# Optimization experiments

Measured on AMD Instinct MI355X. Metric: run time of the kernel, lower is better.

The kernel has to match this reference:

```python
"""Hybrid decoder layer: a macaron pair of half-step SwiGLU FFNs around a Griffin-style
gated parallel merge of two causal token mixers sharing one normalised input and one
combined input projection:
  (A) LongNet-style dilated sliding-window attention, three head groups with
      (window, dilation) = (128,1), (512,4), (2048,16), partial rotary (first quarter of
      each head, theta 500000), group outputs merged by their softmax denominators;
  (B) RWKV-7 time mixing (token shift, data-dependent decay, in-context learning rate,
      vector-valued delta-rule state update, per-head group norm, bonus term, output gate).
Each branch is projected to D_MODEL, multiplied by a per-channel sigmoid gate computed
from the normalised input, summed, and passed through one output projection.

Input  x: (BATCH, SEQ, D_MODEL) float32 residual stream (all other inputs are weights).
Output  : (BATCH, SEQ, D_MODEL), after DEPTH layers and a final RMSNorm.
"""
import jax
import jax.numpy as jnp
from jax import lax

D_MODEL = 1024
BATCH = 8
SEQ = 8192
DEPTH = 1

NORM_EPS = 1e-6
D_FF = 2816

ATTN_HEAD_DIM = 64
ATTN_HEADS_PER_GROUP = 4
ATTN_GROUPS = ((128, 1), (512, 4), (2048, 16))
N_ATTN_GROUPS = 3
ATTN_WIDTH = N_ATTN_GROUPS * ATTN_HEADS_PER_GROUP * ATTN_HEAD_DIM
ATTN_OUT_WIDTH = ATTN_HEADS_PER_GROUP * ATTN_HEAD_DIM
ROPE_THETA = 500000.0
ROPE_DIM = ATTN_HEAD_DIM // 4

RWKV_HEAD_DIM = 64
RWKV_WIDTH = D_MODEL
RWKV_HEADS = RWKV_WIDTH // RWKV_HEAD_DIM
DECAY_LORA = 64
ICLR_LORA = 64
GATE_LORA = 160
RWKV_GN_EPS = 64e-5
RWKV_STREAM = 3 * RWKV_WIDTH + DECAY_LORA + ICLR_LORA + GATE_LORA

IN_COLS = 3 * ATTN_WIDTH + RWKV_STREAM + 2 * D_MODEL


def rms_norm(x, gain):
    xf = x.astype(jnp.float32)
    y = xf * lax.rsqrt(jnp.mean(xf * xf, axis=-1, keepdims=True) + NORM_EPS)
    return (y * gain.astype(jnp.float32)).astype(x.dtype)


def swiglu(h, w_gate, w_up, w_down):
    return (jax.nn.silu(h @ w_gate) * (h @ w_up)) @ w_down


def partial_rope(x, positions):
    half = ROPE_DIM // 2
    inv_freq = jnp.power(ROPE_THETA, -jnp.arange(half, dtype=jnp.float32) * (2.0 / ROPE_DIM))
    ang = positions.astype(jnp.float32)[:, None] * inv_freq[None, :]
    cos = jnp.cos(ang)[None, :, None, :]
    sin = jnp.sin(ang)[None, :, None, :]
    xr = x[..., :ROPE_DIM].astype(jnp.float32)
    x1, x2 = xr[..., :half], xr[..., half:]
    rot = jnp.concatenate([x1 * cos - x2 * sin, x2 * cos + x1 * sin], axis=-1).astype(x.dtype)
    return jnp.concatenate([rot, x[..., ROPE_DIM:]], axis=-1)


def dilated_group(q, k, v, window, dilation):
    '''Causal dilated sliding window: query t attends t, t-d, ..., t-window.
    q, k, v: (B, S, H, Dh). Keys are gathered by stride: the sequence is split into
    `dilation` residue classes, each a subsequence where the pattern is a plain band of
    n = window // dilation previous elements plus self, swept in banded query blocks of n.
    Returns unnormalised output (B,S,H,Dh), row max (B,S,H), denominator (B,S,H), float32.'''
    B, S, H, Dh = q.shape
    n = window // dilation
    L = S // dilation
    nb = -(-L // n)
    Lp = nb * n

    def to_sub(t):
        t = t.reshape(B, L, dilation, H, Dh).transpose(0, 2, 3, 1, 4)
        t = jnp.pad(t, ((0, 0), (0, 0), (0, 0), (0, Lp - L), (0, 0)))
        return t.reshape(B, dilation, H, nb, n, Dh)

    def with_prev(t):
        prev = jnp.pad(t, ((0, 0), (0, 0), (0, 0), (1, 0), (0, 0), (0, 0)))[:, :, :, :-1]
        return jnp.concatenate([prev, t], axis=4)

    def from_sub(t):
        t = t.reshape(B, dilation, H, Lp, t.shape[-1])[:, :, :, :L]
        return t.transpose(0, 3, 1, 2, 4).reshape(B, S, H, t.shape[-1])

    qb = to_sub(q)
    kw = with_prev(to_sub(k))
    vw = with_prev(to_sub(v))
    s = jnp.einsum('brhiqd,brhikd->brhiqk', qb, kw, preferred_element_type=jnp.float32)
    qi = jnp.arange(n)[:, None]
    ki = jnp.arange(2 * n)[None, :]
    rel = qi + n - ki
    band = (rel >= 0) & (rel <= n)
    blk = jnp.arange(nb)[:, None, None]
    valid = band[None] & ((blk > 0) | (ki[None] >= n))
    s = jnp.where(valid, s, -jnp.inf)
    m = jnp.max(s, axis=-1)
    p = jnp.exp(s - m[..., None])
    l = jnp.sum(p, axis=-1)
    acc = jnp.einsum('brhiqk,brhikd->brhiqd', p, vw.astype(jnp.float32))
    return from_sub(acc), from_sub(m[..., None])[..., 0], from_sub(l[..., None])[..., 0]


def dilated_attention(qkv, positions):
    B, S, _ = qkv.shape
    G, Hg, Dh = N_ATTN_GROUPS, ATTN_HEADS_PER_GROUP, ATTN_HEAD_DIM
    q, k, v = jnp.split(qkv, 3, axis=-1)
    q = partial_rope(q.reshape(B, S, G * Hg, Dh), positions) * (Dh ** -0.5)
    k = partial_rope(k.reshape(B, S, G * Hg, Dh), positions)
    v = v.reshape(B, S, G * Hg, Dh)
    accs, ms, ls = [], [], []
    for g, (window, dilation) in enumerate(ATTN_GROUPS):
        sl = slice(g * Hg, (g + 1) * Hg)
        acc, m, l = dilated_group(q[:, :, sl], k[:, :, sl], v[:, :, sl], window, dilation)
        accs.append(acc)
        ms.append(m)
        ls.append(l)
    m_all = jnp.stack(ms)
    c = jnp.exp(m_all - jnp.max(m_all, axis=0))
    num = jnp.sum(c[..., None] * jnp.stack(accs), axis=0)
    den = jnp.sum(c * jnp.stack(ls), axis=0)
    out = (num / den[..., None]).astype(qkv.dtype)
    return out.reshape(B, S, Hg * Dh)


def token_shift(z, mu):
    prev = jnp.pad(z, ((0, 0), (1, 0), (0, 0)))[:, :-1]
    return z + (prev - z) * mu


def wkv7_scan(r, w, k, v, a, b):
    '''RWKV-7 recurrence per head, state S (B,H,Nv,Nk):
    S_t = S_{t-1} diag(w_t) + (S_{t-1} a_t) b_t^T + v_t k_t^T ;  y_t = S_t r_t.
    Inputs (B,S,H,N) float32; returns (B,S,H,N).'''
    B, S, H, N = r.shape

    def step(state, inp):
        r_t, w_t, k_t, v_t, a_t, b_t = inp
        sa = jnp.einsum('bhvk,bhk->bhv', state, a_t)
        state = (state * w_t[:, :, None, :] + sa[..., None] * b_t[:, :, None, :]
                 + v_t[..., None] * k_t[:, :, None, :])
        return state, jnp.einsum('bhvk,bhk->bhv', state, r_t)

    xs = tuple(jnp.moveaxis(t.astype(jnp.float32), 1, 0) for t in (r, w, k, v, a, b))
    _, ys = lax.scan(step, jnp.zeros((B, H, N, N), jnp.float32), xs)
    return jnp.moveaxis(ys, 0, 1)


def rwkv7_time_mix(z, w0, w2, a0, a2, g2, k_k, k_a, r_k, ln_w, ln_b, w_out):
    B, S, _ = z.shape
    RW, H, N = RWKV_WIDTH, RWKV_HEADS, RWKV_HEAD_DIM
    o1, o2, o3 = RW, 2 * RW, 3 * RW
    o4, o5 = o3 + DECAY_LORA, o3 + DECAY_LORA + ICLR_LORA
    r, k, v = z[..., :o1], z[..., o1:o2], z[..., o2:o3]
    zw, za, zg = z[..., o3:o4], z[..., o4:o5], z[..., o5:]
    logw = -jax.nn.softplus(-(w0 + jnp.tanh(zw) @ w2)) - 0.5
    decay = jnp.exp(-jnp.exp(logw.astype(jnp.float32)))
    a = jax.nn.sigmoid(a0 + za @ a2)
    g = jax.nn.sigmoid(zg) @ g2
    kk = (k * k_k).astype(jnp.float32).reshape(B, S, H, N)
    kk = kk / jnp.maximum(jnp.sqrt(jnp.sum(kk * kk, axis=-1, keepdims=True)), 1e-12)
    k = k * (1.0 + (a - 1.0) * k_a)
    rh = r.reshape(B, S, H, N).astype(jnp.float32)
    kh = k.reshape(B, S, H, N).astype(jnp.float32)
    vh = v.reshape(B, S, H, N).astype(jnp.float32)
    ah = a.reshape(B, S, H, N).astype(jnp.float32)
    y = wkv7_scan(rh, decay.reshape(B, S, H, N), kh, vh, -kk, kk * ah)
    mu = jnp.mean(y, axis=-1, keepdims=True)
    var = jnp.mean(jnp.square(y - mu), axis=-1, keepdims=True)
    yn = ((y - mu) * lax.rsqrt(var + RWKV_GN_EPS)).reshape(B, S, RW)
    yn = yn * ln_w.astype(jnp.float32) + ln_b.astype(jnp.float32)
    bonus = (jnp.sum(rh * kh * r_k.astype(jnp.float32), axis=-1, keepdims=True) * vh).reshape(B, S, RW)
    return ((yn + bonus) * g.astype(jnp.float32)).astype(z.dtype) @ w_out


def hybrid_mixer(h, positions, w_in, gate_bias, attn_w_up, rwkv_mu, rwkv_w0, rwkv_w2, rwkv_a0,
                 rwkv_a2, rwkv_g2, rwkv_k_k, rwkv_k_a, rwkv_r_k, rwkv_ln_w, rwkv_ln_b,
                 rwkv_w_out, w_o):
    proj = h @ w_in
    aw, rs = 3 * ATTN_WIDTH, RWKV_STREAM
    gates = jax.nn.sigmoid(proj[..., aw + rs:] + gate_bias)
    y_attn = dilated_attention(proj[..., :aw], positions) @ attn_w_up
    y_rwkv = rwkv7_time_mix(token_shift(proj[..., aw:aw + rs], rwkv_mu), rwkv_w0, rwkv_w2,
                            rwkv_a0, rwkv_a2, rwkv_g2, rwkv_k_k, rwkv_k_a, rwkv_r_k,
                            rwkv_ln_w, rwkv_ln_b, rwkv_w_out)
    merged = gates[..., :D_MODEL] * y_attn + gates[..., D_MODEL:] * y_rwkv
    return merged @ w_o


def setup_inputs(seed: int = 0) -> dict:
    key = jax.random.key(seed)
    ks = iter(jax.random.split(key, 40))
    f32 = jnp.float32

    def nrm(shape, scale):
        return jax.random.normal(next(ks), shape, f32) * scale

    def gain(shape):
        return 1.0 + 0.05 * jax.random.normal(next(ks), shape, f32)

    L, D, F = DEPTH, D_MODEL, D_FF
    RW, H, N = RWKV_WIDTH, RWKV_HEADS, RWKV_HEAD_DIM
    return {
        'x': nrm((BATCH, SEQ, D), 1.0),
        'ffn1_norm': gain((L, D)),
        'ffn1_w_gate': nrm((L, D, F), D ** -0.5),
        'ffn1_w_up': nrm((L, D, F), D ** -0.5),
        'ffn1_w_down': nrm((L, F, D), F ** -0.5),
        'mix_norm': gain((L, D)),
        'w_in': nrm((L, D, IN_COLS), D ** -0.5),
        'gate_bias': nrm((L, 2 * D), 0.1),
        'attn_w_up': nrm((L, ATTN_OUT_WIDTH, D), ATTN_OUT_WIDTH ** -0.5),
        'rwkv_mu': jax.random.uniform(next(ks), (L, RWKV_STREAM), f32),
        'rwkv_w0': jax.random.uniform(next(ks), (L, RW), f32, -6.0, -1.0),
        'rwkv_w2': nrm((L, DECAY_LORA, RW), 0.1 * DECAY_LORA ** -0.5),
        'rwkv_a0': nrm((L, RW), 0.1),
        'rwkv_a2': nrm((L, ICLR_LORA, RW), 0.1 * ICLR_LORA ** -0.5),
        'rwkv_g2': nrm((L, GATE_LORA, RW), GATE_LORA ** -0.5),
        'rwkv_k_k': 0.85 + 0.05 * jax.random.normal(next(ks), (L, RW), f32),
        'rwkv_k_a': gain((L, RW)),
        'rwkv_r_k': nrm((L, H, N), 0.1),
        'rwkv_ln_w': gain((L, RW)),
        'rwkv_ln_b': nrm((L, RW), 0.02),
        'rwkv_w_out': nrm((L, RW, D), RW ** -0.5),
        'w_o': nrm((L, D, D), D ** -0.5),
        'ffn2_norm': gain((L, D)),
        'ffn2_w_gate': nrm((L, D, F), D ** -0.5),
        'ffn2_w_up': nrm((L, D, F), D ** -0.5),
        'ffn2_w_down': nrm((L, F, D), F ** -0.5),
        'final_norm': gain((D,)),
    }


def reference(x, ffn1_norm, ffn1_w_gate, ffn1_w_up, ffn1_w_down, mix_norm, w_in, gate_bias,
              attn_w_up, rwkv_mu, rwkv_w0, rwkv_w2, rwkv_a0, rwkv_a2, rwkv_g2, rwkv_k_k,
              rwkv_k_a, rwkv_r_k, rwkv_ln_w, rwkv_ln_b, rwkv_w_out, w_o, ffn2_norm,
              ffn2_w_gate, ffn2_w_up, ffn2_w_down, final_norm):
    positions = jnp.arange(x.shape[1], dtype=jnp.int32)
    for layer in range(DEPTH):
        x = x + 0.5 * swiglu(rms_norm(x, ffn1_norm[layer]), ffn1_w_gate[layer],
                             ffn1_w_up[layer], ffn1_w_down[layer])
        x = x + hybrid_mixer(rms_norm(x, mix_norm[layer]), positions, w_in[layer],
                             gate_bias[layer], attn_w_up[layer], rwkv_mu[layer],
                             rwkv_w0[layer], rwkv_w2[layer], rwkv_a0[layer], rwkv_a2[layer],
                             rwkv_g2[layer], rwkv_k_k[layer], rwkv_k_a[layer],
                             rwkv_r_k[layer], rwkv_ln_w[layer], rwkv_ln_b[layer],
                             rwkv_w_out[layer], w_o[layer])
        x = x + 0.5 * swiglu(rms_norm(x, ffn2_norm[layer]), ffn2_w_gate[layer],
                             ffn2_w_up[layer], ffn2_w_down[layer])
    return rms_norm(x, final_norm)
```

## Files before the change

### kernel.hip

```cpp
#include <hip/hip_runtime.h>
#include <hip/hip_cooperative_groups.h>
#include <cstdio>
#include <cstdint>
namespace cg = cooperative_groups;

#ifndef MK_MULTI
#define MK_MULTI 0
#endif
#ifndef ATT_REP
#define ATT_REP 1
#endif
#ifndef PROBE_MASK
#define PROBE_MASK 0u
#endif

namespace pg8 {
#define PG8_LAS __attribute__((address_space(3)))
typedef unsigned short bf16_t;
typedef short bf16x8 __attribute__((ext_vector_type(8)));
typedef float f32x4 __attribute__((ext_vector_type(4)));
typedef unsigned u32x4 __attribute__((ext_vector_type(4)));
constexpr int BM = 256, BK = 64, HALF = 128, HTB = HALF * BK * 2, STAGE_BYTES = 8 * HTB, NXCD = 8, WGM = 8;

__host__ __device__ __forceinline__ int lds_byte(int r, int c) { const int st = (r >> 4) * 2 + (c >> 5), rr = r & 15, cc = c & 31, ob = rr * 64 + cc * 2; return st * 1024 + (ob ^ (((ob >> 9) & 1) << 5)); }
__host__ __device__ __forceinline__ void stage_rc(int b, int& R, int& C) { const int st = b / 1024, sb = b % 1024, swz = sb ^ (((sb >> 9) & 1) << 5); R = (st >> 1) * 16 + swz / 64; C = (st & 1) * 32 + (swz % 64) / 2; }
__host__ __device__ __forceinline__ int perm32(int rho) { const int n = rho >> 4, i = rho & 15; return 8 * (i >> 2) + 4 * n + (i & 3); }

struct Unit { int pm, pn; };
struct Gemm { const bf16_t* A; const bf16_t* Bt; int M, N, K, lda, ldb; };

struct StaticOrder {
    int nM, nN, nwg, G, c;
    __host__ __device__ void init(int M, int N, int G_, int c_) { nM = M / BM; nN = N / BM; nwg = nM * nN; G = G_; c = c_; }
    __host__ __device__ bool next(int i, Unit& u) const {
        const long L = (long)i * G + c; if (L >= nwg) return false;
        int wgid = (int)L; { const int q = nwg / NXCD, r = nwg % NXCD, xcd = wgid % NXCD, off = wgid / NXCD; wgid = (xcd < r ? xcd * (q + 1) : r * (q + 1) + (xcd - r) * q) + off; }
        const int nig = WGM * nN, gid = wgid / nig, fm = gid * WGM, gsz = (nM - fm) < WGM ? (nM - fm) : WGM;
        u.pm = fm + ((wgid % nig) % gsz); u.pn = (wgid % nig) / gsz; return true;
    }
};

__device__ __forceinline__ unsigned cvt_pk_bf16(float lo, float hi) { unsigned r; asm volatile("v_cvt_pk_bf16_f32 %0, %1, %2" : "=v"(r) : "v"(lo), "v"(hi)); return r; }

template <class Op> struct EpiOp {
    Op op;
    __device__ __forceinline__ void operator()(const f32x4 (&acc)[2][2][4][2], const Unit& u, int wr, int wc, int fr, int fq) const {
#pragma unroll
        for (int ai = 0; ai < 2; ++ai)
#pragma unroll
            for (int m = 0; m < 4; ++m) {
                const int row = u.pm * BM + ai * HALF + wr * 64 + m * 16 + fr;
                op(acc[ai][0][m][0], acc[ai][0][m][1], acc[ai][1][m][0], acc[ai][1][m][1], row, u.pn, wc, fq);
            }
    }
};

template <class Epi, class Sched>
__device__ __forceinline__ void gemm_phase(PG8_LAS unsigned char* lds, const Gemm g, const Sched& S, const Epi& E) {
    int tid_ = threadIdx.x; asm volatile("" : "+v"(tid_));
    const int tid = tid_, wid = __builtin_amdgcn_readfirstlane(tid >> 6), lane = tid & 63, wr = wid >> 2, wc = wid & 3, fr = lane & 15, fq = lane >> 4;
    const int K = g.K, nt = K / BK;
    unsigned voffA[2], voffB[2];
#pragma unroll
    for (int i = 0; i < 2; ++i) { int R, C; stage_rc(tid * 16 + i * 8192, R, C); const int Rb = (R & ~31) + perm32(R & 31);
        voffA[i] = (unsigned)(R * g.lda + C) * 2u; voffB[i] = (unsigned)(Rb * g.ldb + C) * 2u; }
    const size_t kstep = (size_t)(BK * 2);
    const size_t hstepA = (size_t)HALF * g.lda * 2, hstepB = (size_t)HALF * g.ldb * 2;
    const size_t tstepA = 2 * hstepA, tstepB = 2 * hstepB;
    const unsigned ldsw = (unsigned)wid * 1024u;
    const int aoff = lds_byte(wr * 64 + fr, fq * 8), boff = lds_byte(wc * 32 + fr, fq * 8);
#define PG8_SA(b, h) (((b) * 2 + (h)) * HTB)
#define PG8_SB(b, h) ((4 + (b) * 2 + (h)) * HTB)
#define PG8_STAGE(bufoff, gbase, voff) do { _Pragma("unroll") for (int _i = 0; _i < 2; ++_i) \
        __builtin_amdgcn_global_load_lds((const unsigned*)((const char*)(gbase) + (voff)[_i]), (PG8_LAS unsigned*)(lds + (bufoff) + ldsw + _i * 8192), 16, 0, 0); } while (0)
#define PG8_LDA(dst, b, h) do { _Pragma("unroll") for (int m = 0; m < 4; ++m) _Pragma("unroll") for (int k = 0; k < 2; ++k) dst[m][k] = *(const PG8_LAS bf16x8*)(lds + PG8_SA(b, h) + aoff + m * 2048 + k * 1024); } while (0)
#define PG8_LDB(dst, b, h) do { _Pragma("unroll") for (int n = 0; n < 2; ++n) _Pragma("unroll") for (int k = 0; k < 2; ++k) dst[n][k] = *(const PG8_LAS bf16x8*)(lds + PG8_SB(b, h) + boff + n * 2048 + k * 1024); } while (0)
#define PG8_MMA(ai, bj, At, Bt) do { __builtin_amdgcn_s_setprio(1); _Pragma("unroll") for (int m = 0; m < 4; ++m) _Pragma("unroll") for (int n = 0; n < 2; ++n) _Pragma("unroll") for (int k = 0; k < 2; ++k) \
        acc[ai][bj][m][n] = __builtin_amdgcn_mfma_f32_16x16x32_bf16(Bt[n][k], At[m][k], acc[ai][bj][m][n], 0, 0, 0); __builtin_amdgcn_s_setprio(0); } while (0)
#define PG8_WAIT_V(n) asm volatile("s_waitcnt vmcnt(" #n ")" ::: "memory")
#define PG8_WAIT_L(n) asm volatile("s_waitcnt lgkmcnt(" #n ")" ::: "memory")
#define PG8_BAR __builtin_amdgcn_s_barrier()
#define PG8_SCHED __builtin_amdgcn_sched_barrier(0)
    Unit cur, nxt; int ui = 0;
    if (!S.next(0, cur)) return;
    f32x4 acc[2][2][4][2];
#pragma unroll
    for (int a = 0; a < 2; ++a)
#pragma unroll
        for (int b = 0; b < 2; ++b)
#pragma unroll
            for (int m = 0; m < 4; ++m)
#pragma unroll
                for (int n = 0; n < 2; ++n) acc[a][b][m][n] = (f32x4){0.f, 0.f, 0.f, 0.f};
    bf16x8 At[4][2], B0[2][2], B1[2][2];
    const char* cA = (const char*)g.A + (size_t)cur.pm * tstepA; const char* cB = (const char*)g.Bt + (size_t)cur.pn * tstepB;
    PG8_STAGE(PG8_SB(0, 0), cB, voffB); PG8_STAGE(PG8_SB(0, 1), cB + hstepB, voffB); PG8_STAGE(PG8_SA(0, 0), cA, voffA); PG8_STAGE(PG8_SA(0, 1), cA + hstepA, voffA);
    if (wr == 1) PG8_BAR;
    PG8_WAIT_V(2); PG8_BAR;
    PG8_STAGE(PG8_SB(1, 0), cB + kstep, voffB); PG8_STAGE(PG8_SA(1, 0), cA + kstep, voffA); PG8_STAGE(PG8_SB(1, 1), cB + hstepB + kstep, voffB);
    PG8_WAIT_V(6); PG8_BAR;
    for (;;) {
        const bool has_next = S.next(ui + 1, nxt);
        const char* nA = has_next ? (const char*)g.A + (size_t)nxt.pm * tstepA : cA; const char* nB = has_next ? (const char*)g.Bt + (size_t)nxt.pn * tstepB : cB;
        for (int t = 0; t < nt; t += 2) {
            const bool last = (t == nt - 2);
            const char* a1 = cA + (size_t)(t + 1) * kstep;
            const char* a2 = last ? nA : cA + (size_t)(t + 2) * kstep; const char* b2 = last ? nB : cB + (size_t)(t + 2) * kstep;
            const char* a3 = a2 + kstep; const char* b3 = b2 + kstep;
            PG8_LDB(B0, 0, 0); PG8_LDB(B1, 0, 1); PG8_SCHED; PG8_LDA(At, 0, 0); PG8_STAGE(PG8_SA(1, 1), a1 + hstepA, voffA);
            PG8_WAIT_V(8); PG8_WAIT_L(0); PG8_BAR; PG8_MMA(0, 0, At, B0); PG8_MMA(0, 1, At, B1); PG8_BAR; PG8_SCHED;
            PG8_LDA(At, 0, 1); PG8_STAGE(PG8_SB(0, 0), b2, voffB); PG8_STAGE(PG8_SB(0, 1), b2 + hstepB, voffB); PG8_STAGE(PG8_SA(0, 0), a2, voffA);
            PG8_WAIT_V(8); PG8_WAIT_L(0); PG8_BAR; PG8_MMA(1, 0, At, B0); PG8_MMA(1, 1, At, B1); PG8_BAR; PG8_SCHED;
            PG8_LDB(B0, 1, 0); PG8_LDB(B1, 1, 1); PG8_SCHED; PG8_LDA(At, 1, 0); PG8_STAGE(PG8_SA(0, 1), a2 + hstepA, voffA);
            PG8_WAIT_V(8); PG8_WAIT_L(0); PG8_BAR; PG8_MMA(0, 0, At, B0); PG8_MMA(0, 1, At, B1); PG8_BAR; PG8_SCHED;
            PG8_LDA(At, 1, 1); PG8_STAGE(PG8_SB(1, 0), b3, voffB); PG8_STAGE(PG8_SB(1, 1), b3 + hstepB, voffB); PG8_STAGE(PG8_SA(1, 0), a3, voffA);
            PG8_WAIT_V(8); PG8_WAIT_L(0); PG8_BAR; PG8_MMA(1, 0, At, B0); PG8_MMA(1, 1, At, B1); PG8_BAR; PG8_SCHED;
        }
        if (wr == 0) PG8_BAR;
        E(acc, cur, wr, wc, fr, fq);
        if (!has_next) break;
#pragma unroll
        for (int a = 0; a < 2; ++a)
#pragma unroll
            for (int b = 0; b < 2; ++b)
#pragma unroll
                for (int m = 0; m < 4; ++m)
#pragma unroll
                    for (int n = 0; n < 2; ++n) acc[a][b][m][n] = (f32x4){0.f, 0.f, 0.f, 0.f};
        cur = nxt; cA = nA; cB = nB; ++ui;
        if (wr == 1) PG8_BAR;
    }
    PG8_WAIT_V(0);
    PG8_BAR;
#undef PG8_SA
#undef PG8_SB
#undef PG8_STAGE
#undef PG8_LDA
#undef PG8_LDB
#undef PG8_MMA
#undef PG8_WAIT_V
#undef PG8_WAIT_L
#undef PG8_BAR
#undef PG8_SCHED
}
}

using pg8::bf16_t; using pg8::f32x4; using pg8::u32x4; using pg8::bf16x8;
typedef unsigned u32x2 __attribute__((ext_vector_type(2)));
#define LAS __attribute__((address_space(3)))

constexpr int BATCH = 8, SEQ = 8192, D = 1024, FF = 2816, M = BATCH * SEQ;
constexpr int AW = 768, RS = 3360, INC = 7712;
constexpr int LAW = 384;
constexpr int NWAVES = 8, NT = 512;
constexpr float NORM_EPS = 1e-6f, GN_EPS = 64e-5f;

constexpr size_t MiB = 1u << 20;
constexpr size_t WS_WGU1 = 1 * MiB;
constexpr size_t WS_WD1 = WS_WGU1 + 11 * MiB;
constexpr size_t WS_WGU2 = WS_WD1 + 5 * MiB + MiB / 2;
constexpr size_t WS_WD2 = WS_WGU2 + 11 * MiB;
constexpr size_t WS_WIN = WS_WD2 + 5 * MiB + MiB / 2;
constexpr size_t WS_WUP = WS_WIN + 15 * MiB + MiB / 2;
constexpr size_t WS_WOUT = WS_WUP + MiB / 2;
constexpr size_t WS_WO = WS_WOUT + 2 * MiB;
constexpr size_t WS_LW = WS_WO + 2 * MiB;
constexpr size_t WS_LA2 = WS_LW + MiB / 4;
constexpr size_t WS_LG = WS_LA2 + MiB / 4;
constexpr size_t WS_ROPE = WS_LG + MiB / 2;
static_assert(WS_ROPE + MiB / 2 <= 56 * MiB, "weights region");
constexpr size_t WS_LA = 56 * MiB;
constexpr size_t WS_HALO = 104 * MiB;
constexpr size_t WS_HALOLA = 110 * MiB;
constexpr size_t WS_BC = 111 * MiB;
constexpr size_t WS_LSE = 115 * MiB;
constexpr size_t WS_BRKR = 118 * MiB;
constexpr size_t CH = 128 * MiB;
constexpr size_t WS_C0 = 128 * MiB;
#define WS_C(i) (WS_C0 + (size_t)(i) * CH)
constexpr size_t WS_END = 1024 * MiB;
constexpr int LDS_BYTES = 147456;

__device__ __forceinline__ float bf2f(unsigned short h) { return __uint_as_float(((unsigned)h) << 16); }
__device__ __forceinline__ float bflo(unsigned w) { return __uint_as_float(w << 16); }
__device__ __forceinline__ float bfhi(unsigned w) { return __uint_as_float(w & 0xffff0000u); }
__device__ __forceinline__ unsigned pk2(float lo, float hi) { return pg8::cvt_pk_bf16(lo, hi); }
__device__ __forceinline__ void unpack8(const u32x4 w, float (&f)[8]) { f[0] = bflo(w.x); f[1] = bfhi(w.x); f[2] = bflo(w.y); f[3] = bfhi(w.y); f[4] = bflo(w.z); f[5] = bfhi(w.z); f[6] = bflo(w.w); f[7] = bfhi(w.w); }
__device__ __forceinline__ u32x4 pack8(const float (&f)[8]) { u32x4 w; w.x = pk2(f[0], f[1]); w.y = pk2(f[2], f[3]); w.z = pk2(f[4], f[5]); w.w = pk2(f[6], f[7]); return w; }
__device__ __forceinline__ float sigm(float x) { return __builtin_amdgcn_rcpf(1.f + __expf(-x)); }
__device__ __forceinline__ float wave_sum(float v) {
#pragma unroll
    for (int o = 1; o < 64; o <<= 1) v += __shfl_xor(v, o);
    return v;
}

struct OpGateUp {
    bf16_t* H;
    __device__ __forceinline__ void operator()(const f32x4 g0, const f32x4 g1, const f32x4 u0, const f32x4 u1, int row, int pn, int wc, int fq) const {
        const int col = pn * 128 + wc * 32 + 8 * fq; float o[8];
#pragma unroll
        for (int i = 0; i < 4; ++i) { o[i] = g0[i] * sigm(g0[i]) * u0[i]; o[4 + i] = g1[i] * sigm(g1[i]) * u1[i]; }
        *(u32x4*)(H + (size_t)row * FF + col) = pack8(o);
    }
};
struct OpStoreBf16 {
    bf16_t* O; int ld; float scale;
    __device__ __forceinline__ void operator()(const f32x4 a0, const f32x4 a1, const f32x4 b0, const f32x4 b1, int row, int pn, int wc, int fq) const {
        const int col = pn * 256 + wc * 32 + 8 * fq; float o[8];
#pragma unroll
        for (int i = 0; i < 4; ++i) { o[i] = a0[i] * scale; o[4 + i] = a1[i] * scale; }
        *(u32x4*)(O + (size_t)row * ld + col) = pack8(o);
#pragma unroll
        for (int i = 0; i < 4; ++i) { o[i] = b0[i] * scale; o[4 + i] = b1[i] * scale; }
        *(u32x4*)(O + (size_t)row * ld + col + 128) = pack8(o);
    }
};
struct OpRes {
    const float* base; const bf16_t* dlt; float* out; float scale;
    __device__ __forceinline__ void half(const f32x4 a0, const f32x4 a1, size_t off) const {
        f32x4 r0 = a0 * scale, r1 = a1 * scale;
        if (base) { r0 += *(const f32x4*)(base + off); r1 += *(const f32x4*)(base + off + 4); }
        if (dlt) { float d[8]; unpack8(*(const u32x4*)(dlt + off), d); r0 += (f32x4){d[0], d[1], d[2], d[3]}; r1 += (f32x4){d[4], d[5], d[6], d[7]}; }
        *(f32x4*)(out + off) = r0; *(f32x4*)(out + off + 4) = r1;
    }
    __device__ __forceinline__ void operator()(const f32x4 a0, const f32x4 a1, const f32x4 b0, const f32x4 b1, int row, int pn, int wc, int fq) const {
        const size_t off = (size_t)row * D + pn * 256 + wc * 32 + 8 * fq;
        half(a0, a1, off); half(b0, b1, off + 128);
    }
};
struct OpAttnQKV {
    bf16_t* q; bf16_t* k; bf16_t* v; const float* rope;
    __device__ __forceinline__ void half(const f32x4 a0, const f32x4 a1, bf16_t* dst, int row, int wc, int fq, int which) const {
        float o[8];
#pragma unroll
        for (int i = 0; i < 4; ++i) { o[i] = a0[i]; o[4 + i] = a1[i]; }
        if (which < 2 && (wc & 1) == 0) {
            float p[8];
#pragma unroll
            for (int i = 0; i < 8; ++i) p[i] = __shfl_xor(o[i], 16);
            if (fq < 2) {
                const float* cs = rope + (size_t)(row & (SEQ - 1)) * 16;
                const f32x4 c0 = *(const f32x4*)(cs), c1 = *(const f32x4*)(cs + 4), s0 = *(const f32x4*)(cs + 8), s1 = *(const f32x4*)(cs + 12);
                const float sg = fq == 0 ? -1.f : 1.f;
#pragma unroll
                for (int i = 0; i < 4; ++i) { o[i] = o[i] * c0[i] + sg * p[i] * s0[i]; o[4 + i] = o[4 + i] * c1[i] + sg * p[4 + i] * s1[i]; }
            }
        }
        if (which == 0) {
#pragma unroll
            for (int i = 0; i < 8; ++i) o[i] *= 0.125f;
        }
        *(u32x4*)dst = pack8(o);
    }
    __device__ __forceinline__ void operator()(const f32x4 a0, const f32x4 a1, const f32x4 b0, const f32x4 b1, int row, int pn, int wc, int fq) const {
        const int which = pn / 3, col = (pn - which * 3) * 256 + wc * 32 + 8 * fq;
        bf16_t* base = q + (size_t)which * (CH / 2) + (size_t)row * AW + col;
        half(a0, a1, base, row, wc, fq, which); half(b0, b1, base + 128, row, wc, fq, which);
    }
};
struct OpRwkvZ {
    bf16_t* r; bf16_t* k; bf16_t* v; bf16_t* la; bf16_t* halo; bf16_t* halola;
    __device__ __forceinline__ void operator()(const f32x4 a0, const f32x4 a1, const f32x4 b0, const f32x4 b1, int row, int pn, int wc, int fq) const {
        float o0[8], o1[8];
#pragma unroll
        for (int i = 0; i < 4; ++i) { o0[i] = a0[i]; o0[4 + i] = a1[i]; o1[i] = b0[i]; o1[4 + i] = b1[i]; }
        const u32x4 w0 = pack8(o0), w1 = pack8(o1);
        const bool hrow = (row & 63) == 63;
        if (pn < 12) {
            const int s = pn >> 2, col = (pn & 3) * 256 + wc * 32 + 8 * fq;
            bf16_t* dst = r + (size_t)s * (CH / 2) + (size_t)row * D + col;
            *(u32x4*)dst = w0; *(u32x4*)(dst + 128) = w1;
            if (hrow) { bf16_t* h = halo + (size_t)(row >> 6) * 3072 + s * 1024 + col; *(u32x4*)h = w0; *(u32x4*)(h + 128) = w1; }
        } else {
            const int col = (pn - 12) * 256 + wc * 32 + 8 * fq;
            if (col < 288) { *(u32x4*)(la + (size_t)row * LAW + col) = w0; if (hrow) *(u32x4*)(halola + (size_t)(row >> 6) * LAW + col) = w0; }
            if (col + 128 < 288) { *(u32x4*)(la + (size_t)row * LAW + col + 128) = w1; if (hrow) *(u32x4*)(halola + (size_t)(row >> 6) * LAW + col + 128) = w1; }
        }
    }
};
struct OpGates {
    bf16_t* ga; bf16_t* gr; const float* bias;
    __device__ __forceinline__ void operator()(const f32x4 a0, const f32x4 a1, const f32x4 b0, const f32x4 b1, int row, int pn, int wc, int fq) const {
        const int s = pn >> 2, col = (pn & 3) * 256 + wc * 32 + 8 * fq; const float* bp = bias + s * 1024 + col;
        bf16_t* dst = ga + (size_t)s * (CH / 2) + (size_t)row * D + col; float o[8];
        { const f32x4 c0 = *(const f32x4*)bp, c1 = *(const f32x4*)(bp + 4);
#pragma unroll
          for (int i = 0; i < 4; ++i) { o[i] = sigm(a0[i] + c0[i]); o[4 + i] = sigm(a1[i] + c1[i]); }
          *(u32x4*)dst = pack8(o); }
        { const f32x4 c0 = *(const f32x4*)(bp + 128), c1 = *(const f32x4*)(bp + 132);
#pragma unroll
          for (int i = 0; i < 4; ++i) { o[i] = sigm(b0[i] + c0[i]); o[4 + i] = sigm(b1[i] + c1[i]); }
          *(u32x4*)(dst + 128) = pack8(o); }
    }
};
template <int MODE> struct OpLora {
    bf16_t* O; const float* p0;
    __device__ __forceinline__ float f(float x) const { const float s = sigm(x); return MODE == 0 ? 1.f - __expf(-0.60653065971f * s) : s; }
    __device__ __forceinline__ void operator()(const f32x4 a0, const f32x4 a1, const f32x4 b0, const f32x4 b1, int row, int pn, int wc, int fq) const {
        const int col = pn * 256 + wc * 32 + 8 * fq; const float* bp = p0 + col; bf16_t* dst = O + (size_t)row * D + col; float o[8];
        { const f32x4 c0 = *(const f32x4*)bp, c1 = *(const f32x4*)(bp + 4);
#pragma unroll
          for (int i = 0; i < 4; ++i) { o[i] = f(a0[i] + c0[i]); o[4 + i] = f(a1[i] + c1[i]); }
          *(u32x4*)dst = pack8(o); }
        { const f32x4 c0 = *(const f32x4*)(bp + 128), c1 = *(const f32x4*)(bp + 132);
#pragma unroll
          for (int i = 0; i < 4; ++i) { o[i] = f(b0[i] + c0[i]); o[4 + i] = f(b1[i] + c1[i]); }
          *(u32x4*)(dst + 128) = pack8(o); }
    }
};
struct OpMerge {
    const bf16_t* ga; const bf16_t* ya; const bf16_t* gr; bf16_t* out;
    __device__ __forceinline__ void half(const f32x4 a0, const f32x4 a1, size_t off) const {
        float A[8], Y[8], R[8], o[8]; unpack8(*(const u32x4*)(ga + off), A); unpack8(*(const u32x4*)(ya + off), Y); unpack8(*(const u32x4*)(gr + off), R);
#pragma unroll
        for (int i = 0; i < 4; ++i) { o[i] = A[i] * Y[i] + R[i] * a0[i]; o[4 + i] = A[4 + i] * Y[4 + i] + R[4 + i] * a1[i]; }
        *(u32x4*)(out + off) = pack8(o);
    }
    __device__ __forceinline__ void operator()(const f32x4 a0, const f32x4 a1, const f32x4 b0, const f32x4 b1, int row, int pn, int wc, int fq) const {
        const size_t off = (size_t)row * D + pn * 256 + wc * 32 + 8 * fq;
        half(a0, a1, off); half(b0, b1, off + 128);
    }
};

struct Args {
    const float* in[27]; float* out; unsigned char* ws; int ph_lo, ph_hi;
};
enum { I_X = 0, I_F1N, I_F1G, I_F1U, I_F1D, I_MN, I_WIN, I_GB, I_AUP, I_MU, I_W0, I_W2, I_A0, I_A2, I_G2, I_KK, I_KA, I_RK, I_LNW, I_LNB, I_WOUT, I_WO, I_F2N, I_F2G, I_F2U, I_F2D, I_FN };

__device__ __forceinline__ void tr_job(const float* W0, const float* W1, int ldw, int Ksrc, bf16_t* WT, int ldt, int nrows, int mode, int coff, int climit,
                                       float* scr, int gw, int NGW, int lane) {
    const int nblk = nrows / 32, nitems = (ldt / 64) * nblk;
    for (int it = gw; it < nitems; it += NGW) {
        const int kb = it / nblk, nb = it % nblk, k0 = 64 * kb;
        const float* W = W0; int col0; bool valid = true;
        if (mode == 0) { col0 = coff + 32 * nb; valid = col0 < climit; }
        else { const int tile = nb >> 3, j0 = (nb & 7) * 32; W = j0 < 128 ? W0 : W1; col0 = tile * 128 + (j0 & 127); }
#pragma unroll 8
        for (int i = 0; i < 32; ++i) { const int kk = 2 * i + (lane >> 5), k = k0 + kk;
            scr[kk * 33 + (lane & 31)] = (valid && k < Ksrc) ? W[(size_t)k * ldw + col0 + (lane & 31)] : 0.f; }
        __builtin_amdgcn_s_waitcnt(0); asm volatile("" ::: "memory");
        const int c = lane & 7;
#pragma unroll
        for (int j = 0; j < 4; ++j) { const int n = (lane >> 3) + 8 * j; const float* s = scr + (8 * c) * 33 + n;
            u32x4 o; o.x = pk2(s[0 * 33], s[1 * 33]); o.y = pk2(s[2 * 33], s[3 * 33]); o.z = pk2(s[4 * 33], s[5 * 33]); o.w = pk2(s[6 * 33], s[7 * 33]);
            *(u32x4*)(WT + (size_t)(32 * nb + n) * ldt + k0 + 8 * c) = o; }
        __builtin_amdgcn_s_waitcnt(0); asm volatile("" ::: "memory");
    }
}
__device__ __forceinline__ void norm_row(const float* xrow, const bf16_t* drow, const float* gain, bf16_t* orow, float* frow, int lane) {
    f32x4 v[4]; float s = 0.f;
#pragma unroll
    for (int j = 0; j < 4; ++j) {
        v[j] = *((const f32x4*)xrow + lane + 64 * j);
        if (drow) { const u32x2 w = *((const u32x2*)drow + lane + 64 * j); v[j] += (f32x4){bflo(w.x), bfhi(w.x), bflo(w.y), bfhi(w.y)}; }
        s += (v[j].x * v[j].x + v[j].y * v[j].y) + (v[j].z * v[j].z + v[j].w * v[j].w);
    }
    const float inv = rsqrtf(wave_sum(s) * (1.f / D) + NORM_EPS);
#pragma unroll
    for (int j = 0; j < 4; ++j) {
        const f32x4 gn = *((const f32x4*)gain + lane + 64 * j); const f32x4 o = v[j] * inv * gn;
        if (orow) { u32x2 w; w.x = pk2(o.x, o.y); w.y = pk2(o.z, o.w); *((u32x2*)orow + lane + 64 * j) = w; }
        else *((f32x4*)frow + lane + 64 * j) = o;
    }
}

__device__ __forceinline__ void attn_phase(unsigned char* lds, const bf16_t* Q, const bf16_t* K, const bf16_t* V, bf16_t* Og, float* lse, int G, int bid) {
    bf16_t* Ks = (bf16_t*)lds;
    bf16_t* Vt = (bf16_t*)(lds + 36864);
    int tid_ = threadIdx.x; asm volatile("" : "+v"(tid_));
    const int tid = tid_, w = tid >> 6, lane = tid & 63, fr = lane & 15, fq = lane >> 4;
    for (int u_ = bid; u_ < ATT_REP * BATCH * 12 * 64; u_ += G) {
        const int u = u_ % (BATCH * 12 * 64); const int rb = u & 63, bh = u >> 6, h = bh % 12, b = bh / 12, g = h >> 2, hg = h & 3;
        const int dsh = 2 * g, d = 1 << dsh, nb = 64 >> dsh, r = rb / nb, i = rb % nb;
        const size_t brow = (size_t)b * SEQ;
        __syncthreads();
#pragma unroll
        for (int c = 0; c < 4; ++c) {
            const int p = tid + 512 * c, key = p >> 3, seg = p & 7; const int l = 128 * (i - 1) + key;
            u32x4 val = (u32x4){0u, 0u, 0u, 0u};
            if (l >= 0) val = *(const u32x4*)(K + (brow + (size_t)l * d + r) * AW + h * 64 + seg * 8);
            *(u32x4*)(Ks + key * 72 + seg * 8) = val;
        }
#pragma unroll
        for (int c = 0; c < 4; ++c) {
            const int p = tid + 512 * c, seg = p >> 8, key = p & 255; const int l = 128 * (i - 1) + key;
            u32x4 val = (u32x4){0u, 0u, 0u, 0u};
            if (l >= 0) val = *(const u32x4*)(V + (brow + (size_t)l * d + r) * AW + h * 64 + seg * 8);
            bf16_t* vp = Vt + (seg * 8) * 264 + key;
            vp[0 * 264] = (bf16_t)(val.x & 0xffffu); vp[1 * 264] = (bf16_t)(val.x >> 16); vp[2 * 264] = (bf16_t)(val.y & 0xffffu); vp[3 * 264] = (bf16_t)(val.y >> 16);
            vp[4 * 264] = (bf16_t)(val.z & 0xffffu); vp[5 * 264] = (bf16_t)(val.z >> 16); vp[6 * 264] = (bf16_t)(val.w & 0xffffu); vp[7 * 264] = (bf16_t)(val.w >> 16);
        }
        const size_t rowq = brow + (size_t)(128 * i + 16 * w + fr) * d + r;
        bf16x8 qf[2];
#pragma unroll
        for (int ks = 0; ks < 2; ++ks) qf[ks] = *(const bf16x8*)(Q + rowq * AW + h * 64 + ks * 32 + fq * 8);
        __syncthreads();
        f32x4 s[10];
#pragma unroll
        for (int tt = 0; tt < 10; ++tt) {
            const int T = w + tt, Tc = T < 16 ? T : 15;
            const bf16x8 k0 = *(const bf16x8*)(Ks + (16 * Tc + fr) * 72 + fq * 8), k1 = *(const bf16x8*)(Ks + (16 * Tc + fr) * 72 + 32 + fq * 8);
            f32x4 a = (f32x4){0.f, 0.f, 0.f, 0.f};
            a = __builtin_amdgcn_mfma_f32_16x16x32_bf16(k0, qf[0], a, 0, 0, 0);
            a = __builtin_amdgcn_mfma_f32_16x16x32_bf16(k1, qf[1], a, 0, 0, 0);
            s[tt] = a;
        }
        const int qi = 16 * w + fr; float mx = -INFINITY;
#pragma unroll
        for (int tt = 0; tt < 10; ++tt)
#pragma unroll
            for (int e = 0; e < 4; ++e) {
                const int ki = 16 * (w + tt) + 4 * fq + e;
                const bool valid = (ki >= qi) && (ki <= qi + 128) && (ki < 256) && (i > 0 || ki >= 128);
                s[tt][e] = valid ? s[tt][e] : -INFINITY; mx = fmaxf(mx, s[tt][e]);
            }
        mx = fmaxf(mx, __shfl_xor(mx, 16)); mx = fmaxf(mx, __shfl_xor(mx, 32));
        float l = 0.f;
#pragma unroll
        for (int tt = 0; tt < 10; ++tt)
#pragma unroll
            for (int e = 0; e < 4; ++e) { const float p = __expf(s[tt][e] - mx); s[tt][e] = p; l += p; }
        l += __shfl_xor(l, 16); l += __shfl_xor(l, 32);
        f32x4 o[4];
#pragma unroll
        for (int dt = 0; dt < 4; ++dt) o[dt] = (f32x4){0.f, 0.f, 0.f, 0.f};
#pragma unroll
        for (int s2 = 0; s2 < 5; ++s2) {
            const int T0 = w + 2 * s2, T1 = T0 + 1, T0c = T0 < 16 ? T0 : 15, T1c = T1 < 16 ? T1 : 15;
            union { bf16x8 v; unsigned u[4]; } pf;
            pf.u[0] = pk2(s[2 * s2][0], s[2 * s2][1]); pf.u[1] = pk2(s[2 * s2][2], s[2 * s2][3]);
            pf.u[2] = pk2(s[2 * s2 + 1][0], s[2 * s2 + 1][1]); pf.u[3] = pk2(s[2 * s2 + 1][2], s[2 * s2 + 1][3]);
#pragma unroll
            for (int dt = 0; dt < 4; ++dt) {
                union { bf16x8 v; u32x2 h[2]; } vf;
                vf.h[0] = *(const u32x2*)(Vt + (16 * dt + fr) * 264 + 16 * T0c + 4 * fq);
                vf.h[1] = *(const u32x2*)(Vt + (16 * dt + fr) * 264 + 16 * T1c + 4 * fq);
                o[dt] = __builtin_amdgcn_mfma_f32_16x16x32_bf16(vf.v, pf.v, o[dt], 0, 0, 0);
            }
        }
        const float il = 1.f / l;
        bf16_t* op = Og + ((size_t)g * M + rowq) * 256 + hg * 64 + 4 * fq;
#pragma unroll
        for (int dt = 0; dt < 4; ++dt) { u32x2 wv; wv.x = pk2(o[dt][0] * il, o[dt][1] * il); wv.y = pk2(o[dt][2] * il, o[dt][3] * il); *(u32x2*)(op + 16 * dt) = wv; }
        if (fq == 0) lse[((size_t)g * M + rowq) * 4 + hg] = mx + __logf(l);
    }
    __syncthreads();
}

template <int CTRL> __device__ __forceinline__ float dpp_f(float x) { return __builtin_bit_cast(float, __builtin_amdgcn_update_dpp(0, __builtin_bit_cast(int, x), CTRL, 0xf, 0xf, true)); }
__device__ __forceinline__ float row16_sum(float x) { x += dpp_f<0x128>(x); x += dpp_f<0x124>(x); x += dpp_f<0x122>(x); x += dpp_f<0x121>(x); return x; }
constexpr int TC = 32;
constexpr int SC_BUF = TC * 5 * 64 * 4;
constexpr int SC_V = TC * 32 * 4;
typedef float f32x2 __attribute__((ext_vector_type(2)));
struct ScanOps { f32x4 a, wr, w, b, k; f32x2 bk; float va, vb; };
__device__ __forceinline__ void scan_phase(unsigned char* lds, const bf16_t* Rr, const bf16_t* Wm, const bf16_t* Kp, const bf16_t* Vv, const bf16_t* Kk, const bf16_t* Bb, const float* BRKR, bf16_t* Y, int G, int bid) {
    int tid_ = threadIdx.x; asm volatile("" : "+v"(tid_));
    const int tid = tid_, w = __builtin_amdgcn_readfirstlane(tid >> 6), lane = tid & 63, kq = lane & 15, rw = lane >> 4;
    float* const kb0 = (float*)lds; float* const vb0 = (float*)(lds + 2 * SC_BUF); float* const yb0 = (float*)(lds + 2 * SC_BUF + 2 * SC_V);
    float* const bb0 = (float*)(lds + 2 * SC_BUF + 4 * SC_V);
#define KB(bi) (kb0 + (bi) * (SC_BUF / 4))
#define VB(bi) (vb0 + (bi) * (SC_V / 4))
#define YB(bi) (yb0 + (bi) * (SC_V / 4))
#define BB(bi) (bb0 + (bi) * (TC * 2))
    constexpr int NCH = SEQ / TC;
    for (int u = bid; u < BATCH * 16 * 2; u += G) {
        const int half = u & 1, h = (u >> 1) & 15, b = u >> 5;
        const size_t row0 = (size_t)b * SEQ;
        __syncthreads();
        if (w >= 4) {
            const int ht = tid - 256, st = ht >> 3, sg = ht & 7;
            const size_t goff = (row0 + st) * D + h * 64 + sg * 8;
            const int lo = st * 320 + sg * 8;
            const bool hv = ht < 128, hb = ht >= 128 && ht < 160;
            const bf16_t* pv = Vv + (row0 + (ht >> 2)) * D + h * 64 + half * 32 + (ht & 3) * 8; const int lov = (ht >> 2) * 32 + (ht & 3) * 8;
            const float* pb = BRKR + ((row0 + (ht & 31)) * 16 + h) * 2; const int lob = (ht & 31) * 2;
            bf16_t* yo = Y + (row0 + (ht >> 2)) * D + h * 64 + half * 32 + (ht & 3) * 8;
            struct HReg { u32x4 g0, g1, g2, g3, g4, g5; u32x2 g6; };
            HReg P, Q; P.g5 = (u32x4){0u, 0u, 0u, 0u}; P.g6 = (u32x2){0u, 0u}; Q.g5 = P.g5; Q.g6 = P.g6;
#define SC_ISSUE(X, c) do { const size_t o_ = (size_t)(c) * TC * D; X.g0 = *(const u32x4*)(Rr + goff + o_); X.g1 = *(const u32x4*)(Wm + goff + o_); X.g2 = *(const u32x4*)(Bb + goff + o_); \
                X.g3 = *(const u32x4*)(Kp + goff + o_); X.g4 = *(const u32x4*)(Kk + goff + o_); if (hv) X.g5 = *(const u32x4*)(pv + o_); if (hb) X.g6 = *(const u32x2*)(pb + (size_t)(c) * TC * 32); } while (0)
#define SC_ST8(dst, f) do { *(f32x4*)(dst) = (f32x4){f[0], f[1], f[2], f[3]}; *(f32x4*)((dst) + 4) = (f32x4){f[4], f[5], f[6], f[7]}; } while (0)
#define SC_COMMIT(X, bi) do { float fa_[8], fb_[8]; float* kb_ = KB(bi) + lo; \
                unpack8(X.g0, fa_); unpack8(X.g1, fb_); _Pragma("unroll") for (int i_ = 0; i_ < 8; ++i_) { fb_[i_] = 1.f - fb_[i_]; fa_[i_] *= fb_[i_]; } SC_ST8(kb_ + 64, fa_); SC_ST8(kb_ + 128, fb_); \
                unpack8(X.g2, fa_); SC_ST8(kb_ + 192, fa_); unpack8(X.g3, fa_); SC_ST8(kb_ + 256, fa_); \
                unpack8(X.g4, fa_); _Pragma("unroll") for (int i_ = 0; i_ < 8; ++i_) fa_[i_] = -fa_[i_]; SC_ST8(kb_, fa_); \
                if (hv) { unpack8(X.g5, fa_); float* d_ = VB(bi) + lov; SC_ST8(d_, fa_); } \
                if (hb) { *(f32x2*)(BB(bi) + lob) = (f32x2){__uint_as_float(X.g6.x), __uint_as_float(X.g6.y)}; } } while (0)
#define SC_YOUT(c) do { if (hv) { const float* yp_ = YB((c) & 1) + lov; const f32x4 y0_ = *(const f32x4*)yp_, y1_ = *(const f32x4*)(yp_ + 4); \
                u32x4 o_; o_.x = pk2(y0_.x, y0_.y); o_.y = pk2(y0_.z, y0_.w); o_.z = pk2(y1_.x, y1_.y); o_.w = pk2(y1_.z, y1_.w); *(u32x4*)(yo + (size_t)(c) * TC * D) = o_; } } while (0)
            SC_ISSUE(P, 0); SC_ISSUE(Q, 1); SC_COMMIT(P, 0);
            __syncthreads();
            for (int c = 0; c < NCH; c += 2) {
                if (c + 2 < NCH) SC_ISSUE(P, c + 2);
                if (c > 0) SC_YOUT(c - 1);
                SC_COMMIT(Q, 1);
                __syncthreads();
                if (c + 3 < NCH) SC_ISSUE(Q, c + 3);
                SC_YOUT(c);
                if (c + 2 < NCH) SC_COMMIT(P, 0);
                __syncthreads();
            }
            SC_YOUT(NCH - 1);
        } else {
            const int rowA = w * 8 + rw;
            __syncthreads();
            f32x2 A0 = (f32x2){0.f, 0.f}, A1 = A0, B0 = A0, B1 = A0;
            for (int c = 0; c < NCH; ++c) {
                const int bi = c & 1;
                const float* kbp = KB(bi) + kq * 4; const float* vbp = VB(bi) + rowA; const float* bbp = BB(bi); float* ybp = YB(bi) + rowA;
#define SC_LOAD(dst, t) do { const float* q_ = kbp + (t) * 320; dst.a = *(const f32x4*)q_; dst.wr = *(const f32x4*)(q_ + 64); dst.w = *(const f32x4*)(q_ + 128); dst.b = *(const f32x4*)(q_ + 192); dst.k = *(const f32x4*)(q_ + 256); \
                dst.va = vbp[(t) * 32]; dst.vb = vbp[(t) * 32 + 4]; dst.bk = *(const f32x2*)(bbp + (t) * 2); } while (0)
                ScanOps cur, nxt; SC_LOAD(cur, 0);
                float yrA = 0.f, yrB = 0.f;
#pragma unroll
                for (int t = 0; t < TC; ++t) {
                    if (t + 1 < TC) SC_LOAD(nxt, t + 1);
                    const f32x2 a0 = (f32x2){cur.a.x, cur.a.y}, a1 = (f32x2){cur.a.z, cur.a.w}, q0 = (f32x2){cur.wr.x, cur.wr.y}, q1 = (f32x2){cur.wr.z, cur.wr.w};
                    f32x2 paA = A0 * a0, paB = B0 * a0, pyA = A0 * q0, pyB = B0 * q0;
                    paA = __builtin_elementwise_fma(A1, a1, paA); paB = __builtin_elementwise_fma(B1, a1, paB);
                    pyA = __builtin_elementwise_fma(A1, q1, pyA); pyB = __builtin_elementwise_fma(B1, q1, pyB);
                    float saA = paA.x + paA.y, saB = paB.x + paB.y, ysA = pyA.x + pyA.y, ysB = pyB.x + pyB.y;
                    saA += dpp_f<0x128>(saA); saB += dpp_f<0x128>(saB); ysA += dpp_f<0x128>(ysA); ysB += dpp_f<0x128>(ysB);
                    saA += dpp_f<0x124>(saA); saB += dpp_f<0x124>(saB); ysA += dpp_f<0x124>(ysA); ysB += dpp_f<0x124>(ysB);
                    saA += dpp_f<0x122>(saA); saB += dpp_f<0x122>(saB); ysA += dpp_f<0x122>(ysA); ysB += dpp_f<0x122>(ysB);
                    saA += dpp_f<0x121>(saA); saB += dpp_f<0x121>(saB); ysA += dpp_f<0x121>(ysA); ysB += dpp_f<0x121>(ysB);
                    const f32x2 k0 = (f32x2){cur.k.x, cur.k.y}, k1 = (f32x2){cur.k.z, cur.k.w}, b0 = (f32x2){cur.b.x, cur.b.y}, b1 = (f32x2){cur.b.z, cur.b.w};
                    const f32x2 w0 = (f32x2){cur.w.x, cur.w.y}, w1 = (f32x2){cur.w.z, cur.w.w};
                    const f32x2 sA2 = (f32x2){saA, saA}, sB2 = (f32x2){saB, saB}, vA2 = (f32x2){cur.va, cur.va}, vB2 = (f32x2){cur.vb, cur.vb};
                    f32x2 tA0 = k0 * vA2, tA1 = k1 * vA2, tB0 = k0 * vB2, tB1 = k1 * vB2;
                    tA0 = __builtin_elementwise_fma(b0, sA2, tA0); tA1 = __builtin_elementwise_fma(b1, sA2, tA1);
                    tB0 = __builtin_elementwise_fma(b0, sB2, tB0); tB1 = __builtin_elementwise_fma(b1, sB2, tB1);
                    A0 = __builtin_elementwise_fma(A0, w0, tA0); A1 = __builtin_elementwise_fma(A1, w1, tA1);
                    B0 = __builtin_elementwise_fma(B0, w0, tB0); B1 = __builtin_elementwise_fma(B1, w1, tB1);
                    const float yA = ysA + saA * cur.bk.x + cur.va * cur.bk.y, yB = ysB + saB * cur.bk.x + cur.vb * cur.bk.y;
                    yrA = (kq == (t & 15)) ? yA : yrA; yrB = (kq == (t & 15)) ? yB : yrB;
                    if ((t & 15) == 15) { ybp[(t - 15 + kq) * 32] = yrA; ybp[(t - 15 + kq) * 32 + 4] = yrB; }
                    cur = nxt;
                }
                __syncthreads();
            }
        }
    }
    __syncthreads();
}

#define RLX_AGENT __ATOMIC_RELAXED, __HIP_MEMORY_SCOPE_AGENT
#define XB_TMO      128
#define XB_XCNT(j)  (256  + 64 * (j))
#define XB_XSUB(j)  (1280 + 64 * (j))
#define XB_XGEN(j)  (2304 + 64 * (j))
#define XB_TOP      3328
#define XB_TOPGEN   3392
#define XCD_BAR_WORDS 3456
#define XB_SPIN_CAP (1u << 18)

__device__ __forceinline__ unsigned xb_ld(unsigned* p)              { return __hip_atomic_load(p, __ATOMIC_RELAXED, __HIP_MEMORY_SCOPE_AGENT); }
__device__ __forceinline__ unsigned xb_add(unsigned* p, unsigned v) { return __hip_atomic_fetch_add(p, v, __ATOMIC_RELAXED, __HIP_MEMORY_SCOPE_AGENT); }
__device__ __forceinline__ unsigned xb_xcc_id() { return (unsigned)__builtin_amdgcn_s_getreg((3 << 11) | 20) & 0xFu; }
#define XB_SPIN(cond, bar) do { unsigned _sp = 0; while (cond) { __builtin_amdgcn_s_sleep(1); \
    if ((++_sp & 255u) == 0u) { if (xb_ld(&(bar)[XB_TMO])) break; if (_sp > XB_SPIN_CAP) { atomicAdd(&(bar)[XB_TMO], 1u); break; } } } } while (0)

struct XcdBarrier {
    unsigned* bar; unsigned x;
    volatile LAS unsigned* st;
};

__device__ __forceinline__ XcdBarrier xcd_barrier_post(unsigned* bar, volatile LAS unsigned* st) {
    XcdBarrier b; b.bar = bar; b.x = xb_xcc_id(); b.st = st;
    if (threadIdx.x == 0) (void)xb_add(&bar[XB_XCNT(b.x)], 1u);
    return b;
}
__device__ __forceinline__ void xcd_barrier_complete(unsigned* bar, unsigned x, unsigned& nloc, unsigned& nx) {
    const unsigned G = gridDim.x * gridDim.y * gridDim.z;
    unsigned sum, cnt, mine, sp = 0u;
    for (;;) {
        sum = 0u; cnt = 0u; mine = 0u;
#pragma unroll
        for (unsigned j = 0; j < 16; ++j) { const unsigned c = xb_ld(&bar[XB_XCNT(j)]); sum += c; cnt += (c > 0u) ? 1u : 0u; mine = (j == x) ? c : mine; }
        if (sum == G) break;
        __builtin_amdgcn_s_sleep(1);
        if ((++sp & 255u) == 0u) { if (xb_ld(&bar[XB_TMO])) break; if (sp > XB_SPIN_CAP) { atomicAdd(&bar[XB_TMO], 1u); break; } }
    }
    nloc = mine > 0u ? mine : 1u; nx = cnt > 0u ? cnt : 1u;
}

__device__ __forceinline__ void xcd_barrier(const XcdBarrier& b) {
    asm volatile("s_waitcnt vmcnt(0)" ::: "memory");
    __syncthreads();
    if (threadIdx.x == 0) {
        unsigned* bar = b.bar;
        __builtin_amdgcn_s_waitcnt(0);
        unsigned nloc = b.st[0], nx = b.st[1];
        if (nloc == 0u) { xcd_barrier_complete(bar, b.x, nloc, nx); b.st[0] = nloc; b.st[1] = nx; }
        const unsigned old = xb_add(&bar[XB_XSUB(b.x)], 1u);
        const unsigned gen = old / nloc;
        if (old + 1u == (gen + 1u) * nloc) {
            __builtin_amdgcn_fence(__ATOMIC_RELEASE, "agent");
            asm volatile("s_waitcnt vmcnt(0)" ::: "memory");
            const unsigned og = xb_add(&bar[XB_TOP], 1u);
            const unsigned tg = og / nx;
            if (og + 1u == (tg + 1u) * nx) xb_add(&bar[XB_TOPGEN], 1u);
            else XB_SPIN(xb_ld(&bar[XB_TOPGEN]) == tg, bar);
            __builtin_amdgcn_fence(__ATOMIC_ACQUIRE, "agent");
            xb_add(&bar[XB_XGEN(b.x)], 1u);
            asm volatile("s_waitcnt vmcnt(0)" ::: "memory");
        } else {
            XB_SPIN(xb_ld(&bar[XB_XGEN(b.x)]) == gen, bar);
            __builtin_amdgcn_fence(__ATOMIC_ACQUIRE, "agent");
            asm volatile("s_waitcnt vmcnt(0)" ::: "memory");
        }
    }
    __syncthreads();
}


__global__ void __launch_bounds__(NT, 2) mk_fwd(Args args) {
    extern __shared__ __attribute__((aligned(16))) unsigned char lds[];
    const int G = gridDim.x, bid = blockIdx.x, NGW = G * NWAVES;
    PG8_LAS unsigned char* glds = (PG8_LAS unsigned char*)lds;
    typedef const __attribute__((address_space(4))) Args* ArgP;
#define PH_ARGS() ArgP ap = (ArgP)__builtin_amdgcn_kernarg_segment_ptr(); asm volatile("" : "+s"(ap)); unsigned char* const ws = ap->ws; (void)ws; \
    int tid = threadIdx.x; asm volatile("" : "+v"(tid)); const int lane = tid & 63, wave = __builtin_amdgcn_readfirstlane(tid >> 6), gw = bid * NWAVES + wave; (void)lane; (void)gw
#define INP(i) (ap->in[i])
#define WB(off) ((bf16_t*)(ws + (off)))
#define CB(i) ((bf16_t*)(ws + WS_C(i)))
#define D1P ((bf16_t*)ap->out)
#define YSP ((bf16_t*)((unsigned char*)ap->out + CH))
#define X2P ((float*)(ws + WS_C(2)))
#define ATTOP (CB(0) + (size_t)3 * M * 256)
#if MK_MULTI
    const int lo = args.ph_lo, hi = args.ph_hi; int ph = 0;
#define SEAM() do { ++ph; } while (0)
#define SEAM0() SEAM()
#define IN() (lo <= ph && ph < hi)
#else
    cg::grid_group grid = cg::this_grid();
    unsigned* const barw = (unsigned*)args.ws;
    volatile LAS unsigned* const bst = (volatile LAS unsigned*)((LAS unsigned char*)lds + LDS_BYTES - 64);
    if (threadIdx.x < 2) bst[threadIdx.x] = 0u;
    if (bid == 0) for (int i = threadIdx.x; i < XCD_BAR_WORDS; i += NT) barw[i] = 0u;
    __syncthreads();
    XcdBarrier xbar; xbar.bar = barw; xbar.x = 0; xbar.st = bst;
#define SEAM0() do { __threadfence(); grid.sync(); xbar = xcd_barrier_post(barw, bst); } while (0)
#define SEAM() do { xcd_barrier(xbar); } while (0)
#define IN() true
#endif
#define PHASE(p) for (int rep_ = 0; IN() && rep_ < 1 + (int)((PROBE_MASK >> (p)) & 1u); ++rep_)

    PHASE(0) {
        PH_ARGS();
        float* scr = (float*)(lds + wave * 16384);
        tr_job(INP(I_F1G), INP(I_F1U), FF, D, WB(WS_WGU1), D, 2 * FF, 1, 0, 0, scr, gw, NGW, lane);
        tr_job(INP(I_F1D), nullptr, D, FF, WB(WS_WD1), FF, D, 0, 0, D, scr, gw, NGW, lane);
        tr_job(INP(I_F2G), INP(I_F2U), FF, D, WB(WS_WGU2), D, 2 * FF, 1, 0, 0, scr, gw, NGW, lane);
        tr_job(INP(I_F2D), nullptr, D, FF, WB(WS_WD2), FF, D, 0, 0, D, scr, gw, NGW, lane);
        tr_job(INP(I_WIN), nullptr, INC, D, WB(WS_WIN), D, 5888, 0, 0, 5664, scr, gw, NGW, lane);
        tr_job(INP(I_WIN), nullptr, INC, D, WB(WS_WIN) + (size_t)5888 * D, D, 2048, 0, 5664, INC, scr, gw, NGW, lane);
        tr_job(INP(I_AUP), nullptr, D, 256, WB(WS_WUP), 256, D, 0, 0, D, scr, gw, NGW, lane);
        tr_job(INP(I_WOUT), nullptr, D, D, WB(WS_WOUT), D, D, 0, 0, D, scr, gw, NGW, lane);
        tr_job(INP(I_WO), nullptr, D, D, WB(WS_WO), D, D, 0, 0, D, scr, gw, NGW, lane);
        tr_job(INP(I_W2), nullptr, D, 64, WB(WS_LW), 128, D, 0, 0, D, scr, gw, NGW, lane);
        tr_job(INP(I_A2), nullptr, D, 64, WB(WS_LA2), 128, D, 0, 0, D, scr, gw, NGW, lane);
        tr_job(INP(I_G2), nullptr, D, 160, WB(WS_LG), 256, D, 0, 0, D, scr, gw, NGW, lane);
        for (int i = bid * NT + tid; i < SEQ * 8; i += G * NT) {
            const int pos = i >> 3, j = i & 7;
            const float invf = powf(500000.0f, -(float)j * 0.125f);
            const float ang = (float)pos * invf;
            double rev = (double)ang * 0.15915494309189535; rev -= rint(rev);
            const float rf = (float)rev;
            ((float*)(ws + WS_ROPE))[pos * 16 + j] = __builtin_amdgcn_cosf(rf); ((float*)(ws + WS_ROPE))[pos * 16 + 8 + j] = __builtin_amdgcn_sinf(rf);
        }
        for (int m = gw; m < M; m += NGW) norm_row(INP(I_X) + (size_t)m * D, nullptr, INP(I_F1N), CB(0) + (size_t)m * D, nullptr, lane);
    }
    SEAM0();
    PHASE(1) {
        PH_ARGS();
        pg8::Gemm g{CB(0), WB(WS_WGU1), M, 2 * FF, D, D, D}; pg8::StaticOrder S; S.init(M, 2 * FF, G, bid);
        pg8::EpiOp<OpGateUp> E{{CB(1)}};
        pg8::gemm_phase(glds, g, S, E);
    }
    SEAM();
    PHASE(2) {
        PH_ARGS();
        pg8::Gemm g{CB(1), WB(WS_WD1), M, D, FF, FF, FF}; pg8::StaticOrder S; S.init(M, D, G, bid);
        pg8::EpiOp<OpStoreBf16> E{{D1P, D, 0.5f}};
        pg8::gemm_phase(glds, g, S, E);
    }
    SEAM();
    PHASE(3) {
        PH_ARGS();
        for (int m = gw; m < M; m += NGW) norm_row(INP(I_X) + (size_t)m * D, D1P + (size_t)m * D, INP(I_MN), CB(0) + (size_t)m * D, nullptr, lane);
    }
    SEAM();
    PHASE(4) {
        PH_ARGS();
        { pg8::Gemm g{CB(0), WB(WS_WIN), M, 2304, D, D, D}; pg8::StaticOrder S; S.init(M, 2304, G, bid);
          pg8::EpiOp<OpAttnQKV> E{{CB(1), CB(2), CB(3), ((float*)(ws + WS_ROPE))}};
          pg8::gemm_phase(glds, g, S, E); }
        { pg8::Gemm g{CB(0), WB(WS_WIN) + (size_t)2304 * D, M, 3584, D, D, D}; pg8::StaticOrder S; S.init(M, 3584, G, bid);
          pg8::EpiOp<OpRwkvZ> E{{CB(4), CB(5), CB(6), WB(WS_LA), WB(WS_HALO), WB(WS_HALOLA)}};
          pg8::gemm_phase(glds, g, S, E); }
    }
    SEAM();
    PHASE(5) { PH_ARGS(); attn_phase(lds, CB(1), CB(2), CB(3), CB(0), (float*)(ws + WS_LSE), G, bid); }
    SEAM();
    PHASE(6) {
        PH_ARGS();
        const float* mu = INP(I_MU) + 3072;
        for (int grp = gw; grp < M / 64; grp += NGW) {
            if (lane < 48) {
                const int c0 = lane * 8; bf16_t* base = WB(WS_LA) + (size_t)grp * 64 * LAW + c0;
                if (lane >= 36) { for (int rr = 0; rr < 64; ++rr) *(u32x4*)(base + (size_t)rr * LAW) = (u32x4){0u, 0u, 0u, 0u}; }
                else {
                    float mv[8];
#pragma unroll
                    for (int i = 0; i < 8; ++i) mv[i] = mu[c0 + i];
                    float prev[8];
                    if ((grp & 127) == 0) {
#pragma unroll
                        for (int i = 0; i < 8; ++i) prev[i] = 0.f; }
                    else unpack8(*(const u32x4*)(WB(WS_HALOLA) + (size_t)(grp - 1) * LAW + c0), prev);
                    for (int r8 = 0; r8 < 64; r8 += 8) {
                        u32x4 raw[8];
#pragma unroll
                        for (int j = 0; j < 8; ++j) raw[j] = *(const u32x4*)(base + (size_t)(r8 + j) * LAW);
#pragma unroll
                        for (int j = 0; j < 8; ++j) {
                            float cur[8], o[8]; unpack8(raw[j], cur);
#pragma unroll
                            for (int i = 0; i < 8; ++i) { const float z = cur[i] + (prev[i] - cur[i]) * mv[i];
                                o[i] = c0 < 64 ? (1.f - 2.f * __builtin_amdgcn_rcpf(1.f + __expf(2.f * z))) : (c0 < 128 ? z : sigm(z)); prev[i] = cur[i]; }
                            *(u32x4*)(base + (size_t)(r8 + j) * LAW) = pack8(o);
                        }
                    }
                }
            }
        }
        for (int it = gw; it < M / 2; it += NGW) {
            const int row = it * 2 + (lane >> 5), pc = lane & 31, hg = pc >> 3;
            const float l0 = ((float*)(ws + WS_LSE))[((size_t)0 * M + row) * 4 + hg], l1 = ((float*)(ws + WS_LSE))[((size_t)1 * M + row) * 4 + hg], l2 = ((float*)(ws + WS_LSE))[((size_t)2 * M + row) * 4 + hg];
            const float mx = fmaxf(l0, fmaxf(l1, l2)); float w0 = __expf(l0 - mx), w1 = __expf(l1 - mx), w2 = __expf(l2 - mx);
            const float iw = 1.f / (w0 + w1 + w2); w0 *= iw; w1 *= iw; w2 *= iw;
            float a[8], bb[8], c[8], o[8];
            unpack8(*(const u32x4*)(CB(0) + ((size_t)0 * M + row) * 256 + pc * 8), a); unpack8(*(const u32x4*)(CB(0) + ((size_t)1 * M + row) * 256 + pc * 8), bb);
            unpack8(*(const u32x4*)(CB(0) + ((size_t)2 * M + row) * 256 + pc * 8), c);
#pragma unroll
            for (int i = 0; i < 8; ++i) o[i] = w0 * a[i] + w1 * bb[i] + w2 * c[i];
            *(u32x4*)(ATTOP + (size_t)row * 256 + pc * 8) = pack8(o);
        }
    }
    SEAM();
    PHASE(7) {
        PH_ARGS();
        { pg8::Gemm g{WB(WS_LA), WB(WS_LW), M, D, 128, LAW, 128}; pg8::StaticOrder S; S.init(M, D, G, bid);
          pg8::EpiOp<OpLora<0>> E{{CB(1), INP(I_W0)}};
          pg8::gemm_phase(glds, g, S, E); }
        { pg8::Gemm g{WB(WS_LA) + 64, WB(WS_LA2), M, D, 128, LAW, 128}; pg8::StaticOrder S; S.init(M, D, G, bid);
          pg8::EpiOp<OpLora<1>> E{{CB(3), INP(I_A0)}};
          pg8::gemm_phase(glds, g, S, E); }
    }
    SEAM();
    PHASE(8) {
        PH_ARGS();
        const float* mu = INP(I_MU);
        const int r8 = lane >> 3, seg = lane & 7;
        for (int it = gw; it < (M / 64) * 16; it += NGW) {
            const int grp = it >> 4, h = it & 15, c0 = h * 64 + seg * 8;
            float mur[8], muk[8], muv[8], kkp[8], kap[8], rkp[8];
#pragma unroll
            for (int i = 0; i < 8; ++i) { mur[i] = mu[c0 + i]; muk[i] = mu[1024 + c0 + i]; muv[i] = mu[2048 + c0 + i];
                kkp[i] = INP(I_KK)[c0 + i]; kap[i] = INP(I_KA)[c0 + i]; rkp[i] = INP(I_RK)[c0 + i]; }
            u32x4 cr = (u32x4){0u, 0u, 0u, 0u}, ck = cr, cv = cr;
            if ((grp & 127) != 0) { const bf16_t* hp = WB(WS_HALO) + (size_t)(grp - 1) * 3072 + c0; cr = *(const u32x4*)hp; ck = *(const u32x4*)(hp + 1024); cv = *(const u32x4*)(hp + 2048); }
            for (int ps = 0; ps < 8; ++ps) {
                const size_t row = (size_t)grp * 64 + ps * 8 + r8, off = row * D + c0;
                const u32x4 Rw = *(const u32x4*)(CB(4) + off), Kw = *(const u32x4*)(CB(5) + off), Vw = *(const u32x4*)(CB(6) + off), Aw = *(const u32x4*)(CB(3) + off);
                u32x4 Rp, Kq, Vp;
                Rp.x = __shfl_up(Rw.x, 8); Rp.y = __shfl_up(Rw.y, 8); Rp.z = __shfl_up(Rw.z, 8); Rp.w = __shfl_up(Rw.w, 8);
                Kq.x = __shfl_up(Kw.x, 8); Kq.y = __shfl_up(Kw.y, 8); Kq.z = __shfl_up(Kw.z, 8); Kq.w = __shfl_up(Kw.w, 8);
                Vp.x = __shfl_up(Vw.x, 8); Vp.y = __shfl_up(Vw.y, 8); Vp.z = __shfl_up(Vw.z, 8); Vp.w = __shfl_up(Vw.w, 8);
                if (r8 == 0) { Rp = cr; Kq = ck; Vp = cv; }
                cr.x = __shfl(Rw.x, 56 + seg); cr.y = __shfl(Rw.y, 56 + seg); cr.z = __shfl(Rw.z, 56 + seg); cr.w = __shfl(Rw.w, 56 + seg);
                ck.x = __shfl(Kw.x, 56 + seg); ck.y = __shfl(Kw.y, 56 + seg); ck.z = __shfl(Kw.z, 56 + seg); ck.w = __shfl(Kw.w, 56 + seg);
                cv.x = __shfl(Vw.x, 56 + seg); cv.y = __shfl(Vw.y, 56 + seg); cv.z = __shfl(Vw.z, 56 + seg); cv.w = __shfl(Vw.w, 56 + seg);
                float rc[8], rp[8], kc[8], kp[8], vc[8], vp[8], av[8];
                unpack8(Rw, rc); unpack8(Rp, rp); unpack8(Kw, kc); unpack8(Kq, kp); unpack8(Vw, vc); unpack8(Vp, vp); unpack8(Aw, av);
                float ro[8], ko[8], vo[8], kko[8], bo[8]; float ss = 0.f, bs = 0.f;
#pragma unroll
                for (int i = 0; i < 8; ++i) {
                    ro[i] = rc[i] + (rp[i] - rc[i]) * mur[i]; const float kz = kc[i] + (kp[i] - kc[i]) * muk[i]; vo[i] = vc[i] + (vp[i] - vc[i]) * muv[i];
                    kko[i] = kz * kkp[i]; ss += kko[i] * kko[i];
                    ko[i] = kz * (1.f + (av[i] - 1.f) * kap[i]); bs += ro[i] * ko[i] * rkp[i];
                }
                ss += __shfl_xor(ss, 1); ss += __shfl_xor(ss, 2); ss += __shfl_xor(ss, 4);
                bs += __shfl_xor(bs, 1); bs += __shfl_xor(bs, 2); bs += __shfl_xor(bs, 4);
                const float inv = 1.f / fmaxf(sqrtf(ss), 1e-12f);
#pragma unroll
                for (int i = 0; i < 8; ++i) { kko[i] *= inv; bo[i] = kko[i] * av[i]; }
                const u32x4 rq = pack8(ro), kq8 = pack8(ko), bq = pack8(bo);
                *(u32x4*)(CB(4) + off) = rq; *(u32x4*)(CB(5) + off) = kq8; *(u32x4*)(CB(6) + off) = pack8(vo);
                *(u32x4*)(CB(2) + off) = pack8(kko); *(u32x4*)(CB(3) + off) = bq;
                float rr_[8], kr_[8], br_[8]; unpack8(rq, rr_); unpack8(kq8, kr_); unpack8(bq, br_);
                float sbr = 0.f, skr = 0.f;
#pragma unroll
                for (int i = 0; i < 8; ++i) { sbr += br_[i] * rr_[i]; skr += kr_[i] * rr_[i]; }
                sbr += __shfl_xor(sbr, 1); sbr += __shfl_xor(sbr, 2); sbr += __shfl_xor(sbr, 4);
                skr += __shfl_xor(skr, 1); skr += __shfl_xor(skr, 2); skr += __shfl_xor(skr, 4);
                if (seg == 0) { ((float*)(ws + WS_BC))[row * 16 + h] = bs; *(f32x2*)((float*)(ws + WS_BRKR) + (row * 16 + h) * 2) = (f32x2){sbr, skr}; }
            }
        }
    }
    SEAM();
    PHASE(9) { PH_ARGS(); scan_phase(lds, CB(4), CB(1), CB(5), CB(6), CB(2), CB(3), (const float*)(ws + WS_BRKR), YSP, G, bid); }
    SEAM();
    PHASE(10) {
        PH_ARGS();
        { pg8::Gemm g{WB(WS_LA) + 128, WB(WS_LG), M, D, 256, LAW, 256}; pg8::StaticOrder S; S.init(M, D, G, bid);
          pg8::EpiOp<OpStoreBf16> E{{CB(1), D, 1.0f}};
          pg8::gemm_phase(glds, g, S, E); }
        for (int m = gw; m < M; m += NGW) norm_row(INP(I_X) + (size_t)m * D, D1P + (size_t)m * D, INP(I_MN), CB(2) + (size_t)m * D, nullptr, lane);
    }
    SEAM();
    PHASE(11) {
        PH_ARGS();
        const int r8 = lane >> 3, seg = lane & 7;
        for (int it = gw; it < (M / 8) * 16; it += NGW) {
            const int h = it & 15; const size_t row = (size_t)(it >> 4) * 8 + r8; const int c0 = h * 64 + seg * 8; const size_t off = row * D + c0;
            float yv[8], vv[8], gv[8], o[8];
            unpack8(*(const u32x4*)(YSP + off), yv); unpack8(*(const u32x4*)(CB(6) + off), vv); unpack8(*(const u32x4*)(CB(1) + off), gv);
            const float bc = ((float*)(ws + WS_BC))[row * 16 + h];
            float s = 0.f;
#pragma unroll
            for (int i = 0; i < 8; ++i) s += yv[i];
            s += __shfl_xor(s, 1); s += __shfl_xor(s, 2); s += __shfl_xor(s, 4);
            const float mean = s * (1.f / 64.f); float q = 0.f;
#pragma unroll
            for (int i = 0; i < 8; ++i) { yv[i] -= mean; q += yv[i] * yv[i]; }
            q += __shfl_xor(q, 1); q += __shfl_xor(q, 2); q += __shfl_xor(q, 4);
            const float rstd = rsqrtf(q * (1.f / 64.f) + GN_EPS);
#pragma unroll
            for (int i = 0; i < 8; ++i) o[i] = (yv[i] * rstd * INP(I_LNW)[c0 + i] + INP(I_LNB)[c0 + i] + bc * vv[i]) * gv[i];
            *(u32x4*)(CB(3) + off) = pack8(o);
        }
    }
    SEAM();
    PHASE(12) {
        PH_ARGS();
        { pg8::Gemm g{CB(2), WB(WS_WIN) + (size_t)5888 * D, M, 2048, D, D, D}; pg8::StaticOrder S; S.init(M, 2048, G, bid);
          pg8::EpiOp<OpGates> E{{CB(4), CB(5), INP(I_GB)}};
          pg8::gemm_phase(glds, g, S, E); }
        { pg8::Gemm g{ATTOP, WB(WS_WUP), M, D, 256, 256, 256}; pg8::StaticOrder S; S.init(M, D, G, bid);
          pg8::EpiOp<OpStoreBf16> E{{CB(6), D, 1.0f}};
          pg8::gemm_phase(glds, g, S, E); }
    }
    SEAM();
    PHASE(13) {
        PH_ARGS();
        pg8::Gemm g{CB(3), WB(WS_WOUT), M, D, D, D, D}; pg8::StaticOrder S; S.init(M, D, G, bid);
        pg8::EpiOp<OpMerge> E{{CB(4), CB(6), CB(5), CB(1)}};
        pg8::gemm_phase(glds, g, S, E);
    }
    SEAM();
    PHASE(14) {
        PH_ARGS();
        pg8::Gemm g{CB(1), WB(WS_WO), M, D, D, D, D}; pg8::StaticOrder S; S.init(M, D, G, bid);
        pg8::EpiOp<OpRes> E{{INP(I_X), D1P, X2P, 1.0f}};
        pg8::gemm_phase(glds, g, S, E);
    }
    SEAM();
    PHASE(15) {
        PH_ARGS();
        for (int m = gw; m < M; m += NGW) norm_row(X2P + (size_t)m * D, nullptr, INP(I_F2N), CB(0) + (size_t)m * D, nullptr, lane);
    }
    SEAM();
    PHASE(16) {
        PH_ARGS();
        pg8::Gemm g{CB(0), WB(WS_WGU2), M, 2 * FF, D, D, D}; pg8::StaticOrder S; S.init(M, 2 * FF, G, bid);
        pg8::EpiOp<OpGateUp> E{{CB(4)}};
        pg8::gemm_phase(glds, g, S, E);
    }
    SEAM();
    PHASE(17) {
        PH_ARGS();
        pg8::Gemm g{CB(4), WB(WS_WD2), M, D, FF, FF, FF}; pg8::StaticOrder S; S.init(M, D, G, bid);
        pg8::EpiOp<OpRes> E{{X2P, nullptr, ap->out, 0.5f}};
        pg8::gemm_phase(glds, g, S, E);
    }
    SEAM();
    PHASE(18) {
        PH_ARGS();
        for (int m = gw; m < M; m += NGW) norm_row(ap->out + (size_t)m * D, nullptr, INP(I_FN), nullptr, ap->out + (size_t)m * D, lane);
    }
}
constexpr int N_PHASES = 19;

extern "C" void kernel_launch(void* const* d_in, const int* in_sizes, int n_in, void* d_out, int out_size, void* d_ws, size_t ws_size, hipStream_t stream) {
    static int grid = 0;
    if (grid == 0) {
        if (n_in != 27 || in_sizes[0] != M * D || out_size != M * D || ws_size < WS_END) { fprintf(stderr, "kernel_launch: unexpected shapes (n_in %d, in0 %d, out %d, ws %zu)\n", n_in, n_in > 0 ? in_sizes[0] : -1, out_size, ws_size); grid = -1; return; }
        int dev = 0, cus = 0, per_cu = 0;
        hipGetDevice(&dev); hipDeviceGetAttribute(&cus, hipDeviceAttributeMultiprocessorCount, dev);
        if (hipFuncSetAttribute((const void*)mk_fwd, hipFuncAttributeMaxDynamicSharedMemorySize, LDS_BYTES) != hipSuccess) { fprintf(stderr, "kernel_launch: hipFuncSetAttribute failed\n"); grid = -1; return; }
        if (hipOccupancyMaxActiveBlocksPerMultiprocessor(&per_cu, (const void*)mk_fwd, NT, LDS_BYTES) != hipSuccess || per_cu < 1) { fprintf(stderr, "kernel_launch: occupancy query says %d\n", per_cu); per_cu = 1; }
        (void)hipGetLastError();
        grid = cus;
    }
    if (grid < 0) return;
    Args a{};
    for (int i = 0; i < 27; ++i) a.in[i] = (const float*)d_in[i];
    a.out = (float*)d_out; a.ws = (unsigned char*)d_ws;
#if MK_MULTI
    for (int p = 0; p < N_PHASES; ++p) { a.ph_lo = p; a.ph_hi = p + 1; hipLaunchKernelGGL(mk_fwd, dim3(grid), dim3(NT), LDS_BYTES, stream, a); }
#else
    a.ph_lo = 0; a.ph_hi = N_PHASES;
    void* kargs[] = {&a};
    hipError_t e = hipLaunchCooperativeKernel((const void*)mk_fwd, dim3(grid), dim3(NT), kargs, LDS_BYTES, stream);
    if (e != hipSuccess) fprintf(stderr, "kernel_launch: cooperative launch failed: %s (grid %d)\n", hipGetErrorString(e), grid);
#endif
}
```

Before: 6.395 ms.

## Fuse RWKV token-shift prep into scan, prefetch attention KV, widen weight transpose

The separate RWKV preprocessing phase (token shift, k normalisation, bonus terms) is removed and its arithmetic is folded into the scan's staging loader, which now reads the current and previous rows directly. The v token shift is recomputed in the group-norm phase. The scan inner loop is reorganised so each lane handles eight state columns and uses DPP reductions. Attention now prefetches the next unit's K/V into registers while the current unit computes. The weight transpose is widened to 64 columns with vector loads, and the halo layout for the decay LoRA is halved to 32-row groups. Together these aim to cut one full pass over the large intermediate buffers and to hide global-load latency, at the cost of more register pressure and redundant previous-row reads.

```diff
diff --git a/kernel.hip b/kernel.hip
--- a/kernel.hip
+++ b/kernel.hip
@@ -171,7 +171,7 @@
 static_assert(WS_ROPE + MiB / 2 <= 56 * MiB, "weights region");
 constexpr size_t WS_LA = 56 * MiB;
 constexpr size_t WS_HALO = 104 * MiB;
-constexpr size_t WS_HALOLA = 110 * MiB;
+constexpr size_t WS_HALOLA = 104 * MiB;
 constexpr size_t WS_BC = 111 * MiB;
 constexpr size_t WS_LSE = 115 * MiB;
 constexpr size_t WS_BRKR = 118 * MiB;
@@ -265,16 +265,15 @@
 #pragma unroll
         for (int i = 0; i < 4; ++i) { o0[i] = a0[i]; o0[4 + i] = a1[i]; o1[i] = b0[i]; o1[4 + i] = b1[i]; }
         const u32x4 w0 = pack8(o0), w1 = pack8(o1);
-        const bool hrow = (row & 63) == 63;
+        const bool hrow = (row & 31) == 31;
         if (pn < 12) {
             const int s = pn >> 2, col = (pn & 3) * 256 + wc * 32 + 8 * fq;
             bf16_t* dst = r + (size_t)s * (CH / 2) + (size_t)row * D + col;
             *(u32x4*)dst = w0; *(u32x4*)(dst + 128) = w1;
-            if (hrow) { bf16_t* h = halo + (size_t)(row >> 6) * 3072 + s * 1024 + col; *(u32x4*)h = w0; *(u32x4*)(h + 128) = w1; }
         } else {
             const int col = (pn - 12) * 256 + wc * 32 + 8 * fq;
-            if (col < 288) { *(u32x4*)(la + (size_t)row * LAW + col) = w0; if (hrow) *(u32x4*)(halola + (size_t)(row >> 6) * LAW + col) = w0; }
-            if (col + 128 < 288) { *(u32x4*)(la + (size_t)row * LAW + col + 128) = w1; if (hrow) *(u32x4*)(halola + (size_t)(row >> 6) * LAW + col + 128) = w1; }
+            if (col < 288) { *(u32x4*)(la + (size_t)row * LAW + col) = w0; if (hrow) *(u32x4*)(halola + (size_t)(row >> 5) * LAW + col) = w0; }
+            if (col + 128 < 288) { *(u32x4*)(la + (size_t)row * LAW + col + 128) = w1; if (hrow) *(u32x4*)(halola + (size_t)(row >> 5) * LAW + col + 128) = w1; }
         }
     }
 };
@@ -329,21 +328,29 @@
 
 __device__ __forceinline__ void tr_job(const float* W0, const float* W1, int ldw, int Ksrc, bf16_t* WT, int ldt, int nrows, int mode, int coff, int climit,
                                        float* scr, int gw, int NGW, int lane) {
-    const int nblk = nrows / 32, nitems = (ldt / 64) * nblk;
+    const int nblk = nrows / 64, nitems = (ldt / 64) * nblk;
     for (int it = gw; it < nitems; it += NGW) {
         const int kb = it / nblk, nb = it % nblk, k0 = 64 * kb;
-        const float* W = W0; int col0; bool valid = true;
-        if (mode == 0) { col0 = coff + 32 * nb; valid = col0 < climit; }
-        else { const int tile = nb >> 3, j0 = (nb & 7) * 32; W = j0 < 128 ? W0 : W1; col0 = tile * 128 + (j0 & 127); }
-#pragma unroll 8
-        for (int i = 0; i < 32; ++i) { const int kk = 2 * i + (lane >> 5), k = k0 + kk;
-            scr[kk * 33 + (lane & 31)] = (valid && k < Ksrc) ? W[(size_t)k * ldw + col0 + (lane & 31)] : 0.f; }
+        const float* Wh[2]; int ch[2]; bool vh[2];
+#pragma unroll
+        for (int hh = 0; hh < 2; ++hh) {
+            const int nb32 = 2 * nb + hh;
+            if (mode == 0) { ch[hh] = coff + 32 * nb32; vh[hh] = ch[hh] < climit; Wh[hh] = W0; }
+            else { const int tile = nb32 >> 3, j0 = (nb32 & 7) * 32; Wh[hh] = j0 < 128 ? W0 : W1; ch[hh] = tile * 128 + (j0 & 127); vh[hh] = true; }
+        }
+        const int r4 = lane >> 4, pc = lane & 15, hsel = pc >> 3;
+        const float* Wsel = hsel ? Wh[1] : Wh[0]; const int csel = (hsel ? ch[1] : ch[0]) + (pc & 7) * 4; const bool vsel = hsel ? vh[1] : vh[0];
+        f32x4 v[16];
+#pragma unroll
+        for (int i = 0; i < 16; ++i) { const int k = k0 + 4 * i + r4; v[i] = (vsel && k < Ksrc) ? *(const f32x4*)(Wsel + (size_t)k * ldw + csel) : (f32x4){0.f, 0.f, 0.f, 0.f}; }
+#pragma unroll
+        for (int i = 0; i < 16; ++i) { float* d = scr + (4 * i + r4) * 65 + pc * 4; d[0] = v[i].x; d[1] = v[i].y; d[2] = v[i].z; d[3] = v[i].w; }
         __builtin_amdgcn_s_waitcnt(0); asm volatile("" ::: "memory");
         const int c = lane & 7;
 #pragma unroll
-        for (int j = 0; j < 4; ++j) { const int n = (lane >> 3) + 8 * j; const float* s = scr + (8 * c) * 33 + n;
-            u32x4 o; o.x = pk2(s[0 * 33], s[1 * 33]); o.y = pk2(s[2 * 33], s[3 * 33]); o.z = pk2(s[4 * 33], s[5 * 33]); o.w = pk2(s[6 * 33], s[7 * 33]);
-            *(u32x4*)(WT + (size_t)(32 * nb + n) * ldt + k0 + 8 * c) = o; }
+        for (int j = 0; j < 8; ++j) { const int n = (lane >> 3) + 8 * j; const float* sp = scr + (8 * c) * 65 + n;
+            u32x4 o; o.x = pk2(sp[0 * 65], sp[1 * 65]); o.y = pk2(sp[2 * 65], sp[3 * 65]); o.z = pk2(sp[4 * 65], sp[5 * 65]); o.w = pk2(sp[6 * 65], sp[7 * 65]);
+            *(u32x4*)(WT + (size_t)(64 * nb + n) * ldt + k0 + 8 * c) = o; }
         __builtin_amdgcn_s_waitcnt(0); asm volatile("" ::: "memory");
     }
 }
@@ -364,29 +371,36 @@
     }
 }
 
+struct AttnUnit { int b, h, g, hg, d, r, i; };
+__device__ __forceinline__ AttnUnit attn_decode(int u) {
+    AttnUnit a; const int rb = u & 63, bh = u >> 6; a.h = bh % 12; a.b = bh / 12; a.g = a.h >> 2; a.hg = a.h & 3;
+    const int dsh = 2 * a.g, nb = 64 >> dsh; a.d = 1 << dsh; a.r = rb / nb; a.i = rb % nb; return a;
+}
 __device__ __forceinline__ void attn_phase(unsigned char* lds, const bf16_t* Q, const bf16_t* K, const bf16_t* V, bf16_t* Og, float* lse, int G, int bid) {
     bf16_t* Ks = (bf16_t*)lds;
     bf16_t* Vt = (bf16_t*)(lds + 36864);
     int tid_ = threadIdx.x; asm volatile("" : "+v"(tid_));
     const int tid = tid_, w = tid >> 6, lane = tid & 63, fr = lane & 15, fq = lane >> 4;
-    for (int u_ = bid; u_ < ATT_REP * BATCH * 12 * 64; u_ += G) {
-        const int u = u_ % (BATCH * 12 * 64); const int rb = u & 63, bh = u >> 6, h = bh % 12, b = bh / 12, g = h >> 2, hg = h & 3;
-        const int dsh = 2 * g, d = 1 << dsh, nb = 64 >> dsh, r = rb / nb, i = rb % nb;
-        const size_t brow = (size_t)b * SEQ;
+    constexpr int NU = ATT_REP * BATCH * 12 * 64;
+    u32x4 kreg[4], vreg[4];
+#define ATT_LOADKV(uu) do { const AttnUnit n_ = attn_decode((uu) % (BATCH * 12 * 64)); const size_t br_ = (size_t)n_.b * SEQ; \
+        _Pragma("unroll") for (int c_ = 0; c_ < 4; ++c_) { const int p_ = tid + 512 * c_; \
+            { const int key_ = p_ >> 3, seg_ = p_ & 7, l_ = 128 * (n_.i - 1) + key_; kreg[c_] = (u32x4){0u, 0u, 0u, 0u}; \
+              if (l_ >= 0) kreg[c_] = *(const u32x4*)(K + (br_ + (size_t)l_ * n_.d + n_.r) * AW + n_.h * 64 + seg_ * 8); } \
+            { const int seg_ = p_ >> 8, key_ = p_ & 255, l_ = 128 * (n_.i - 1) + key_; vreg[c_] = (u32x4){0u, 0u, 0u, 0u}; \
+              if (l_ >= 0) vreg[c_] = *(const u32x4*)(V + (br_ + (size_t)l_ * n_.d + n_.r) * AW + n_.h * 64 + seg_ * 8); } } } while (0)
+    if (bid < NU) ATT_LOADKV(bid);
+    for (int u_ = bid; u_ < NU; u_ += G) {
+        const AttnUnit U = attn_decode(u_ % (BATCH * 12 * 64));
+        const int h = U.h, g = U.g, hg = U.hg, d = U.d, r = U.r, i = U.i;
+        const size_t brow = (size_t)U.b * SEQ;
         __syncthreads();
 #pragma unroll
         for (int c = 0; c < 4; ++c) {
-            const int p = tid + 512 * c, key = p >> 3, seg = p & 7; const int l = 128 * (i - 1) + key;
-            u32x4 val = (u32x4){0u, 0u, 0u, 0u};
-            if (l >= 0) val = *(const u32x4*)(K + (brow + (size_t)l * d + r) * AW + h * 64 + seg * 8);
-            *(u32x4*)(Ks + key * 72 + seg * 8) = val;
-        }
-#pragma unroll
-        for (int c = 0; c < 4; ++c) {
-            const int p = tid + 512 * c, seg = p >> 8, key = p & 255; const int l = 128 * (i - 1) + key;
-            u32x4 val = (u32x4){0u, 0u, 0u, 0u};
-            if (l >= 0) val = *(const u32x4*)(V + (brow + (size_t)l * d + r) * AW + h * 64 + seg * 8);
-            bf16_t* vp = Vt + (seg * 8) * 264 + key;
+            const int p = tid + 512 * c;
+            *(u32x4*)(Ks + (p >> 3) * 72 + (p & 7) * 8) = kreg[c];
+            const u32x4 val = vreg[c];
+            bf16_t* vp = Vt + ((p >> 8) * 8) * 264 + (p & 255);
             vp[0 * 264] = (bf16_t)(val.x & 0xffffu); vp[1 * 264] = (bf16_t)(val.x >> 16); vp[2 * 264] = (bf16_t)(val.y & 0xffffu); vp[3 * 264] = (bf16_t)(val.y >> 16);
             vp[4 * 264] = (bf16_t)(val.z & 0xffffu); vp[5 * 264] = (bf16_t)(val.z >> 16); vp[6 * 264] = (bf16_t)(val.w & 0xffffu); vp[7 * 264] = (bf16_t)(val.w >> 16);
         }
@@ -394,6 +408,7 @@
         bf16x8 qf[2];
 #pragma unroll
         for (int ks = 0; ks < 2; ++ks) qf[ks] = *(const bf16x8*)(Q + rowq * AW + h * 64 + ks * 32 + fq * 8);
+        if (u_ + G < NU) ATT_LOADKV(u_ + G);
         __syncthreads();
         f32x4 s[10];
 #pragma unroll
@@ -453,8 +468,8 @@
 constexpr int SC_BUF = TC * 5 * 64 * 4;
 constexpr int SC_V = TC * 32 * 4;
 typedef float f32x2 __attribute__((ext_vector_type(2)));
-struct ScanOps { f32x4 a, wr, w, b, k; f32x2 bk; float va, vb; };
-__device__ __forceinline__ void scan_phase(unsigned char* lds, const bf16_t* Rr, const bf16_t* Wm, const bf16_t* Kp, const bf16_t* Vv, const bf16_t* Kk, const bf16_t* Bb, const float* BRKR, bf16_t* Y, int G, int bid) {
+struct ScanOps { f32x4 a0, a1, q0, q1, w0, w1, b0, b1, k0, k1; f32x2 bk; float v; };
+__device__ __forceinline__ void scan_phase(unsigned char* lds, const bf16_t* Rz, const bf16_t* Wm, const bf16_t* Kz, const bf16_t* Vz, const bf16_t* Aa, const float* mu, const float* pkk, const float* pka, const float* prk, float* BCo, bf16_t* Y, int G, int bid) {
     int tid_ = threadIdx.x; asm volatile("" : "+v"(tid_));
     const int tid = tid_, w = __builtin_amdgcn_readfirstlane(tid >> 6), lane = tid & 63, kq = lane & 15, rw = lane >> 4;
     float* const kb0 = (float*)lds; float* const vb0 = (float*)(lds + 2 * SC_BUF); float* const yb0 = (float*)(lds + 2 * SC_BUF + 2 * SC_V);
@@ -472,71 +487,86 @@
             const int ht = tid - 256, st = ht >> 3, sg = ht & 7;
             const size_t goff = (row0 + st) * D + h * 64 + sg * 8;
             const int lo = st * 320 + sg * 8;
-            const bool hv = ht < 128, hb = ht >= 128 && ht < 160;
-            const bf16_t* pv = Vv + (row0 + (ht >> 2)) * D + h * 64 + half * 32 + (ht & 3) * 8; const int lov = (ht >> 2) * 32 + (ht & 3) * 8;
-            const float* pb = BRKR + ((row0 + (ht & 31)) * 16 + h) * 2; const int lob = (ht & 31) * 2;
-            bf16_t* yo = Y + (row0 + (ht >> 2)) * D + h * 64 + half * 32 + (ht & 3) * 8;
-            struct HReg { u32x4 g0, g1, g2, g3, g4, g5; u32x2 g6; };
-            HReg P, Q; P.g5 = (u32x4){0u, 0u, 0u, 0u}; P.g6 = (u32x2){0u, 0u}; Q.g5 = P.g5; Q.g6 = P.g6;
-#define SC_ISSUE(X, c) do { const size_t o_ = (size_t)(c) * TC * D; X.g0 = *(const u32x4*)(Rr + goff + o_); X.g1 = *(const u32x4*)(Wm + goff + o_); X.g2 = *(const u32x4*)(Bb + goff + o_); \
-                X.g3 = *(const u32x4*)(Kp + goff + o_); X.g4 = *(const u32x4*)(Kk + goff + o_); if (hv) X.g5 = *(const u32x4*)(pv + o_); if (hb) X.g6 = *(const u32x2*)(pb + (size_t)(c) * TC * 32); } while (0)
+            const bool hv = ht < 128;
+            const size_t voff = (row0 + (ht >> 2)) * D + h * 64 + half * 32 + (ht & 3) * 8; const int lov = (ht >> 2) * 32 + (ht & 3) * 8;
+            bf16_t* yo = Y + voff;
+            float mur[8], muk[8], muv[8], kkp[8], kap[8], rkp[8];
+#pragma unroll
+            for (int i = 0; i < 8; ++i) { const int cc = h * 64 + sg * 8 + i; mur[i] = mu[cc]; muk[i] = mu[1024 + cc]; kkp[i] = pkk[cc]; kap[i] = pka[cc]; rkp[i] = prk[cc];
+                muv[i] = mu[2048 + h * 64 + half * 32 + (ht & 3) * 8 + i]; }
+            struct HReg { u32x4 rc, rp, kc, kp, om, aa, vc, vp; };
+            HReg P, Q; P.vc = (u32x4){0u, 0u, 0u, 0u}; P.vp = P.vc; Q.vc = P.vc; Q.vp = P.vc;
+            const u32x4 z4 = (u32x4){0u, 0u, 0u, 0u};
+#define SC_ISSUE(X, c) do { const size_t o_ = (size_t)(c) * TC * D; const bool first_ = ((c) == 0 && st == 0); \
+                X.rc = *(const u32x4*)(Rz + goff + o_); X.kc = *(const u32x4*)(Kz + goff + o_); X.om = *(const u32x4*)(Wm + goff + o_); X.aa = *(const u32x4*)(Aa + goff + o_); \
+                X.rp = first_ ? z4 : *(const u32x4*)(Rz + goff + o_ - D); X.kp = first_ ? z4 : *(const u32x4*)(Kz + goff + o_ - D); \
+                if (hv) { X.vc = *(const u32x4*)(Vz + voff + o_); X.vp = ((c) == 0 && ht < 4) ? z4 : *(const u32x4*)(Vz + voff + o_ - D); } } while (0)
 #define SC_ST8(dst, f) do { *(f32x4*)(dst) = (f32x4){f[0], f[1], f[2], f[3]}; *(f32x4*)((dst) + 4) = (f32x4){f[4], f[5], f[6], f[7]}; } while (0)
-#define SC_COMMIT(X, bi) do { float fa_[8], fb_[8]; float* kb_ = KB(bi) + lo; \
-                unpack8(X.g0, fa_); unpack8(X.g1, fb_); _Pragma("unroll") for (int i_ = 0; i_ < 8; ++i_) { fb_[i_] = 1.f - fb_[i_]; fa_[i_] *= fb_[i_]; } SC_ST8(kb_ + 64, fa_); SC_ST8(kb_ + 128, fb_); \
-                unpack8(X.g2, fa_); SC_ST8(kb_ + 192, fa_); unpack8(X.g3, fa_); SC_ST8(kb_ + 256, fa_); \
-                unpack8(X.g4, fa_); _Pragma("unroll") for (int i_ = 0; i_ < 8; ++i_) fa_[i_] = -fa_[i_]; SC_ST8(kb_, fa_); \
-                if (hv) { unpack8(X.g5, fa_); float* d_ = VB(bi) + lov; SC_ST8(d_, fa_); } \
-                if (hb) { *(f32x2*)(BB(bi) + lob) = (f32x2){__uint_as_float(X.g6.x), __uint_as_float(X.g6.y)}; } } while (0)
+#define SC_COMMIT(X, bi, c) do { float rc_[8], rp_[8], kc_[8], kp_[8], om_[8], av_[8]; float* kb_ = KB(bi) + lo; \
+                unpack8(X.rc, rc_); unpack8(X.rp, rp_); unpack8(X.kc, kc_); unpack8(X.kp, kp_); unpack8(X.om, om_); unpack8(X.aa, av_); \
+                float kk_[8], ko_[8], bo_[8], wr_[8]; float ss_ = 0.f, bs_ = 0.f, sbr_ = 0.f, skr_ = 0.f; \
+                _Pragma("unroll") for (int i_ = 0; i_ < 8; ++i_) { const float r_ = rc_[i_] + (rp_[i_] - rc_[i_]) * mur[i_]; const float kz_ = kc_[i_] + (kp_[i_] - kc_[i_]) * muk[i_]; \
+                    kk_[i_] = kz_ * kkp[i_]; ss_ += kk_[i_] * kk_[i_]; ko_[i_] = kz_ * (1.f + (av_[i_] - 1.f) * kap[i_]); bs_ += r_ * ko_[i_] * rkp[i_]; skr_ += ko_[i_] * r_; \
+                    om_[i_] = 1.f - om_[i_]; wr_[i_] = om_[i_] * r_; rc_[i_] = r_; } \
+                ss_ += __shfl_xor(ss_, 1); ss_ += __shfl_xor(ss_, 2); ss_ += __shfl_xor(ss_, 4); \
+                const float inv_ = 1.f / fmaxf(sqrtf(ss_), 1e-12f); \
+                _Pragma("unroll") for (int i_ = 0; i_ < 8; ++i_) { const float k2_ = kk_[i_] * inv_; bo_[i_] = k2_ * av_[i_]; sbr_ += bo_[i_] * rc_[i_]; kk_[i_] = -k2_; } \
+                bs_ += __shfl_xor(bs_, 1); bs_ += __shfl_xor(bs_, 2); bs_ += __shfl_xor(bs_, 4); \
+                sbr_ += __shfl_xor(sbr_, 1); sbr_ += __shfl_xor(sbr_, 2); sbr_ += __shfl_xor(sbr_, 4); \
+                skr_ += __shfl_xor(skr_, 1); skr_ += __shfl_xor(skr_, 2); skr_ += __shfl_xor(skr_, 4); \
+                SC_ST8(kb_, kk_); SC_ST8(kb_ + 64, wr_); SC_ST8(kb_ + 128, om_); SC_ST8(kb_ + 192, bo_); SC_ST8(kb_ + 256, ko_); \
+                if (sg == 0) { *(f32x2*)(BB(bi) + st * 2) = (f32x2){sbr_, skr_}; if (half == 0) BCo[(row0 + (size_t)(c) * TC + st) * 16 + h] = bs_; } \
+                if (hv) { float vc_[8], vp_[8]; unpack8(X.vc, vc_); unpack8(X.vp, vp_); _Pragma("unroll") for (int i_ = 0; i_ < 8; ++i_) vc_[i_] += (vp_[i_] - vc_[i_]) * muv[i_]; float* d_ = VB(bi) + lov; SC_ST8(d_, vc_); } } while (0)
 #define SC_YOUT(c) do { if (hv) { const float* yp_ = YB((c) & 1) + lov; const f32x4 y0_ = *(const f32x4*)yp_, y1_ = *(const f32x4*)(yp_ + 4); \
                 u32x4 o_; o_.x = pk2(y0_.x, y0_.y); o_.y = pk2(y0_.z, y0_.w); o_.z = pk2(y1_.x, y1_.y); o_.w = pk2(y1_.z, y1_.w); *(u32x4*)(yo + (size_t)(c) * TC * D) = o_; } } while (0)
-            SC_ISSUE(P, 0); SC_ISSUE(Q, 1); SC_COMMIT(P, 0);
+            SC_ISSUE(P, 0); SC_ISSUE(Q, 1); SC_COMMIT(P, 0, 0);
             __syncthreads();
             for (int c = 0; c < NCH; c += 2) {
                 if (c + 2 < NCH) SC_ISSUE(P, c + 2);
                 if (c > 0) SC_YOUT(c - 1);
-                SC_COMMIT(Q, 1);
+                SC_COMMIT(Q, 1, c + 1);
                 __syncthreads();
                 if (c + 3 < NCH) SC_ISSUE(Q, c + 3);
                 SC_YOUT(c);
-                if (c + 2 < NCH) SC_COMMIT(P, 0);
+                if (c + 2 < NCH) SC_COMMIT(P, 0, c + 2);
                 __syncthreads();
             }
             SC_YOUT(NCH - 1);
         } else {
-            const int rowA = w * 8 + rw;
+            const int kq8 = lane & 7, rowA = w * 8 + (lane >> 3);
             __syncthreads();
-            f32x2 A0 = (f32x2){0.f, 0.f}, A1 = A0, B0 = A0, B1 = A0;
+            f32x2 S0 = (f32x2){0.f, 0.f}, S1 = S0, S2 = S0, S3 = S0;
             for (int c = 0; c < NCH; ++c) {
                 const int bi = c & 1;
-                const float* kbp = KB(bi) + kq * 4; const float* vbp = VB(bi) + rowA; const float* bbp = BB(bi); float* ybp = YB(bi) + rowA;
-#define SC_LOAD(dst, t) do { const float* q_ = kbp + (t) * 320; dst.a = *(const f32x4*)q_; dst.wr = *(const f32x4*)(q_ + 64); dst.w = *(const f32x4*)(q_ + 128); dst.b = *(const f32x4*)(q_ + 192); dst.k = *(const f32x4*)(q_ + 256); \
-                dst.va = vbp[(t) * 32]; dst.vb = vbp[(t) * 32 + 4]; dst.bk = *(const f32x2*)(bbp + (t) * 2); } while (0)
-                ScanOps cur, nxt; SC_LOAD(cur, 0);
-                float yrA = 0.f, yrB = 0.f;
+                const float* kbp = KB(bi) + kq8 * 8; const float* vbp = VB(bi) + rowA; const float* bbp = BB(bi); float* ybp = YB(bi) + rowA;
+#define SC_LOAD(dst, t) do { const float* q_ = kbp + (t) * 320; dst.a0 = *(const f32x4*)q_; dst.a1 = *(const f32x4*)(q_ + 4); dst.q0 = *(const f32x4*)(q_ + 64); dst.q1 = *(const f32x4*)(q_ + 68); \
+                dst.w0 = *(const f32x4*)(q_ + 128); dst.w1 = *(const f32x4*)(q_ + 132); dst.b0 = *(const f32x4*)(q_ + 192); dst.b1 = *(const f32x4*)(q_ + 196); dst.k0 = *(const f32x4*)(q_ + 256); dst.k1 = *(const f32x4*)(q_ + 260); \
+                dst.v = vbp[(t) * 32]; dst.bk = *(const f32x2*)(bbp + (t) * 2); } while (0)
+#define LO2(V_) ((f32x2){(V_).x, (V_).y})
+#define HI2(V_) ((f32x2){(V_).z, (V_).w})
+                ScanOps o0, o1, o2; SC_LOAD(o0, 0); SC_LOAD(o1, 1);
+                float yr = 0.f;
 #pragma unroll
                 for (int t = 0; t < TC; ++t) {
-                    if (t + 1 < TC) SC_LOAD(nxt, t + 1);
-                    const f32x2 a0 = (f32x2){cur.a.x, cur.a.y}, a1 = (f32x2){cur.a.z, cur.a.w}, q0 = (f32x2){cur.wr.x, cur.wr.y}, q1 = (f32x2){cur.wr.z, cur.wr.w};
-                    f32x2 paA = A0 * a0, paB = B0 * a0, pyA = A0 * q0, pyB = B0 * q0;
-                    paA = __builtin_elementwise_fma(A1, a1, paA); paB = __builtin_elementwise_fma(B1, a1, paB);
-                    pyA = __builtin_elementwise_fma(A1, q1, pyA); pyB = __builtin_elementwise_fma(B1, q1, pyB);
-                    float saA = paA.x + paA.y, saB = paB.x + paB.y, ysA = pyA.x + pyA.y, ysB = pyB.x + pyB.y;
-                    saA += dpp_f<0x128>(saA); saB += dpp_f<0x128>(saB); ysA += dpp_f<0x128>(ysA); ysB += dpp_f<0x128>(ysB);
-                    saA += dpp_f<0x124>(saA); saB += dpp_f<0x124>(saB); ysA += dpp_f<0x124>(ysA); ysB += dpp_f<0x124>(ysB);
-                    saA += dpp_f<0x122>(saA); saB += dpp_f<0x122>(saB); ysA += dpp_f<0x122>(ysA); ysB += dpp_f<0x122>(ysB);
-                    saA += dpp_f<0x121>(saA); saB += dpp_f<0x121>(saB); ysA += dpp_f<0x121>(ysA); ysB += dpp_f<0x121>(ysB);
-                    const f32x2 k0 = (f32x2){cur.k.x, cur.k.y}, k1 = (f32x2){cur.k.z, cur.k.w}, b0 = (f32x2){cur.b.x, cur.b.y}, b1 = (f32x2){cur.b.z, cur.b.w};
-                    const f32x2 w0 = (f32x2){cur.w.x, cur.w.y}, w1 = (f32x2){cur.w.z, cur.w.w};
-                    const f32x2 sA2 = (f32x2){saA, saA}, sB2 = (f32x2){saB, saB}, vA2 = (f32x2){cur.va, cur.va}, vB2 = (f32x2){cur.vb, cur.vb};
-                    f32x2 tA0 = k0 * vA2, tA1 = k1 * vA2, tB0 = k0 * vB2, tB1 = k1 * vB2;
-                    tA0 = __builtin_elementwise_fma(b0, sA2, tA0); tA1 = __builtin_elementwise_fma(b1, sA2, tA1);
-                    tB0 = __builtin_elementwise_fma(b0, sB2, tB0); tB1 = __builtin_elementwise_fma(b1, sB2, tB1);
-                    A0 = __builtin_elementwise_fma(A0, w0, tA0); A1 = __builtin_elementwise_fma(A1, w1, tA1);
-                    B0 = __builtin_elementwise_fma(B0, w0, tB0); B1 = __builtin_elementwise_fma(B1, w1, tB1);
-                    const float yA = ysA + saA * cur.bk.x + cur.va * cur.bk.y, yB = ysB + saB * cur.bk.x + cur.vb * cur.bk.y;
-                    yrA = (kq == (t & 15)) ? yA : yrA; yrB = (kq == (t & 15)) ? yB : yrB;
-                    if ((t & 15) == 15) { ybp[(t - 15 + kq) * 32] = yrA; ybp[(t - 15 + kq) * 32 + 4] = yrB; }
-                    cur = nxt;
+                    if (t + 2 < TC) SC_LOAD(o2, t + 2);
+                    f32x2 pa = S0 * LO2(o0.a0), py = S0 * LO2(o0.q0);
+                    pa = __builtin_elementwise_fma(S1, HI2(o0.a0), pa); py = __builtin_elementwise_fma(S1, HI2(o0.q0), py);
+                    pa = __builtin_elementwise_fma(S2, LO2(o0.a1), pa); py = __builtin_elementwise_fma(S2, LO2(o0.q1), py);
+                    pa = __builtin_elementwise_fma(S3, HI2(o0.a1), pa); py = __builtin_elementwise_fma(S3, HI2(o0.q1), py);
+                    float sa = pa.x + pa.y, ys = py.x + py.y;
+                    sa += dpp_f<0x141>(sa); ys += dpp_f<0x141>(ys);
+                    sa += dpp_f<0xB1>(sa); ys += dpp_f<0xB1>(ys);
+                    sa += dpp_f<0x4E>(sa); ys += dpp_f<0x4E>(ys);
+                    const f32x2 sa2 = (f32x2){sa, sa}, v2 = (f32x2){o0.v, o0.v};
+                    f32x2 t0 = LO2(o0.k0) * v2, t1 = HI2(o0.k0) * v2, t2 = LO2(o0.k1) * v2, t3 = HI2(o0.k1) * v2;
+                    t0 = __builtin_elementwise_fma(LO2(o0.b0), sa2, t0); t1 = __builtin_elementwise_fma(HI2(o0.b0), sa2, t1);
+                    t2 = __builtin_elementwise_fma(LO2(o0.b1), sa2, t2); t3 = __builtin_elementwise_fma(HI2(o0.b1), sa2, t3);
+                    S0 = __builtin_elementwise_fma(S0, LO2(o0.w0), t0); S1 = __builtin_elementwise_fma(S1, HI2(o0.w0), t1);
+                    S2 = __builtin_elementwise_fma(S2, LO2(o0.w1), t2); S3 = __builtin_elementwise_fma(S3, HI2(o0.w1), t3);
+                    const float y = ys + sa * o0.bk.x + o0.v * o0.bk.y;
+                    yr = (kq8 == (t & 7)) ? y : yr;
+                    if ((t & 7) == 7) ybp[(t - 7 + kq8) * 32] = yr;
+                    o0 = o1; o1 = o2;
                 }
                 __syncthreads();
             }
@@ -650,7 +680,7 @@
 
     PHASE(0) {
         PH_ARGS();
-        float* scr = (float*)(lds + wave * 16384);
+        float* scr = (float*)(lds + wave * 16896);
         tr_job(INP(I_F1G), INP(I_F1U), FF, D, WB(WS_WGU1), D, 2 * FF, 1, 0, 0, scr, gw, NGW, lane);
         tr_job(INP(I_F1D), nullptr, D, FF, WB(WS_WD1), FF, D, 0, 0, D, scr, gw, NGW, lane);
         tr_job(INP(I_F2G), INP(I_F2U), FF, D, WB(WS_WGU2), D, 2 * FF, 1, 0, 0, scr, gw, NGW, lane);
@@ -708,20 +738,20 @@
     PHASE(6) {
         PH_ARGS();
         const float* mu = INP(I_MU) + 3072;
-        for (int grp = gw; grp < M / 64; grp += NGW) {
+        for (int grp = gw; grp < M / 32; grp += NGW) {
             if (lane < 48) {
-                const int c0 = lane * 8; bf16_t* base = WB(WS_LA) + (size_t)grp * 64 * LAW + c0;
-                if (lane >= 36) { for (int rr = 0; rr < 64; ++rr) *(u32x4*)(base + (size_t)rr * LAW) = (u32x4){0u, 0u, 0u, 0u}; }
+                const int c0 = lane * 8; bf16_t* base = WB(WS_LA) + (size_t)grp * 32 * LAW + c0;
+                if (lane >= 36) { for (int rr = 0; rr < 32; ++rr) *(u32x4*)(base + (size_t)rr * LAW) = (u32x4){0u, 0u, 0u, 0u}; }
                 else {
                     float mv[8];
 #pragma unroll
                     for (int i = 0; i < 8; ++i) mv[i] = mu[c0 + i];
                     float prev[8];
-                    if ((grp & 127) == 0) {
+                    if ((grp & 255) == 0) {
 #pragma unroll
                         for (int i = 0; i < 8; ++i) prev[i] = 0.f; }
                     else unpack8(*(const u32x4*)(WB(WS_HALOLA) + (size_t)(grp - 1) * LAW + c0), prev);
-                    for (int r8 = 0; r8 < 64; r8 += 8) {
+                    for (int r8 = 0; r8 < 32; r8 += 8) {
                         u32x4 raw[8];
 #pragma unroll
                         for (int j = 0; j < 8; ++j) raw[j] = *(const u32x4*)(base + (size_t)(r8 + j) * LAW);
@@ -761,58 +791,7 @@
           pg8::gemm_phase(glds, g, S, E); }
     }
     SEAM();
-    PHASE(8) {
-        PH_ARGS();
-        const float* mu = INP(I_MU);
-        const int r8 = lane >> 3, seg = lane & 7;
-        for (int it = gw; it < (M / 64) * 16; it += NGW) {
-            const int grp = it >> 4, h = it & 15, c0 = h * 64 + seg * 8;
-            float mur[8], muk[8], muv[8], kkp[8], kap[8], rkp[8];
-#pragma unroll
-            for (int i = 0; i < 8; ++i) { mur[i] = mu[c0 + i]; muk[i] = mu[1024 + c0 + i]; muv[i] = mu[2048 + c0 + i];
-                kkp[i] = INP(I_KK)[c0 + i]; kap[i] = INP(I_KA)[c0 + i]; rkp[i] = INP(I_RK)[c0 + i]; }
-            u32x4 cr = (u32x4){0u, 0u, 0u, 0u}, ck = cr, cv = cr;
-            if ((grp & 127) != 0) { const bf16_t* hp = WB(WS_HALO) + (size_t)(grp - 1) * 3072 + c0; cr = *(const u32x4*)hp; ck = *(const u32x4*)(hp + 1024); cv = *(const u32x4*)(hp + 2048); }
-            for (int ps = 0; ps < 8; ++ps) {
-                const size_t row = (size_t)grp * 64 + ps * 8 + r8, off = row * D + c0;
-                const u32x4 Rw = *(const u32x4*)(CB(4) + off), Kw = *(const u32x4*)(CB(5) + off), Vw = *(const u32x4*)(CB(6) + off), Aw = *(const u32x4*)(CB(3) + off);
-                u32x4 Rp, Kq, Vp;
-                Rp.x = __shfl_up(Rw.x, 8); Rp.y = __shfl_up(Rw.y, 8); Rp.z = __shfl_up(Rw.z, 8); Rp.w = __shfl_up(Rw.w, 8);
-                Kq.x = __shfl_up(Kw.x, 8); Kq.y = __shfl_up(Kw.y, 8); Kq.z = __shfl_up(Kw.z, 8); Kq.w = __shfl_up(Kw.w, 8);
-                Vp.x = __shfl_up(Vw.x, 8); Vp.y = __shfl_up(Vw.y, 8); Vp.z = __shfl_up(Vw.z, 8); Vp.w = __shfl_up(Vw.w, 8);
-                if (r8 == 0) { Rp = cr; Kq = ck; Vp = cv; }
-                cr.x = __shfl(Rw.x, 56 + seg); cr.y = __shfl(Rw.y, 56 + seg); cr.z = __shfl(Rw.z, 56 + seg); cr.w = __shfl(Rw.w, 56 + seg);
-                ck.x = __shfl(Kw.x, 56 + seg); ck.y = __shfl(Kw.y, 56 + seg); ck.z = __shfl(Kw.z, 56 + seg); ck.w = __shfl(Kw.w, 56 + seg);
-                cv.x = __shfl(Vw.x, 56 + seg); cv.y = __shfl(Vw.y, 56 + seg); cv.z = __shfl(Vw.z, 56 + seg); cv.w = __shfl(Vw.w, 56 + seg);
-                float rc[8], rp[8], kc[8], kp[8], vc[8], vp[8], av[8];
-                unpack8(Rw, rc); unpack8(Rp, rp); unpack8(Kw, kc); unpack8(Kq, kp); unpack8(Vw, vc); unpack8(Vp, vp); unpack8(Aw, av);
-                float ro[8], ko[8], vo[8], kko[8], bo[8]; float ss = 0.f, bs = 0.f;
-#pragma unroll
-                for (int i = 0; i < 8; ++i) {
-                    ro[i] = rc[i] + (rp[i] - rc[i]) * mur[i]; const float kz = kc[i] + (kp[i] - kc[i]) * muk[i]; vo[i] = vc[i] + (vp[i] - vc[i]) * muv[i];
-                    kko[i] = kz * kkp[i]; ss += kko[i] * kko[i];
-                    ko[i] = kz * (1.f + (av[i] - 1.f) * kap[i]); bs += ro[i] * ko[i] * rkp[i];
-                }
-                ss += __shfl_xor(ss, 1); ss += __shfl_xor(ss, 2); ss += __shfl_xor(ss, 4);
-                bs += __shfl_xor(bs, 1); bs += __shfl_xor(bs, 2); bs += __shfl_xor(bs, 4);
-                const float inv = 1.f / fmaxf(sqrtf(ss), 1e-12f);
-#pragma unroll
-                for (int i = 0; i < 8; ++i) { kko[i] *= inv; bo[i] = kko[i] * av[i]; }
-                const u32x4 rq = pack8(ro), kq8 = pack8(ko), bq = pack8(bo);
-                *(u32x4*)(CB(4) + off) = rq; *(u32x4*)(CB(5) + off) = kq8; *(u32x4*)(CB(6) + off) = pack8(vo);
-                *(u32x4*)(CB(2) + off) = pack8(kko); *(u32x4*)(CB(3) + off) = bq;
-                float rr_[8], kr_[8], br_[8]; unpack8(rq, rr_); unpack8(kq8, kr_); unpack8(bq, br_);
-                float sbr = 0.f, skr = 0.f;
-#pragma unroll
-                for (int i = 0; i < 8; ++i) { sbr += br_[i] * rr_[i]; skr += kr_[i] * rr_[i]; }
-                sbr += __shfl_xor(sbr, 1); sbr += __shfl_xor(sbr, 2); sbr += __shfl_xor(sbr, 4);
-                skr += __shfl_xor(skr, 1); skr += __shfl_xor(skr, 2); skr += __shfl_xor(skr, 4);
-                if (seg == 0) { ((float*)(ws + WS_BC))[row * 16 + h] = bs; *(f32x2*)((float*)(ws + WS_BRKR) + (row * 16 + h) * 2) = (f32x2){sbr, skr}; }
-            }
-        }
-    }
-    SEAM();
-    PHASE(9) { PH_ARGS(); scan_phase(lds, CB(4), CB(1), CB(5), CB(6), CB(2), CB(3), (const float*)(ws + WS_BRKR), YSP, G, bid); }
+    PHASE(9) { PH_ARGS(); scan_phase(lds, CB(4), CB(1), CB(5), CB(6), CB(3), INP(I_MU), INP(I_KK), INP(I_KA), INP(I_RK), (float*)(ws + WS_BC), YSP, G, bid); }
     SEAM();
     PHASE(10) {
         PH_ARGS();
@@ -829,6 +808,9 @@
             const int h = it & 15; const size_t row = (size_t)(it >> 4) * 8 + r8; const int c0 = h * 64 + seg * 8; const size_t off = row * D + c0;
             float yv[8], vv[8], gv[8], o[8];
             unpack8(*(const u32x4*)(YSP + off), yv); unpack8(*(const u32x4*)(CB(6) + off), vv); unpack8(*(const u32x4*)(CB(1) + off), gv);
+            { float vp[8]; const u32x4 z4 = (u32x4){0u, 0u, 0u, 0u}; unpack8((row & (SEQ - 1)) == 0 ? z4 : *(const u32x4*)(CB(6) + off - D), vp);
+#pragma unroll
+              for (int i = 0; i < 8; ++i) vv[i] += (vp[i] - vv[i]) * INP(I_MU)[2048 + c0 + i]; }
             const float bc = ((float*)(ws + WS_BC))[row * 16 + h];
             float s = 0.f;
 #pragma unroll
```

Result: faster. 5.994 ms (-6.3%).
